# Kernel tuning notes

Measured on AMD Instinct MI355X. Metric: run time of the kernel, lower is better.

The kernel has to match this reference:

```python
"""Two-layer chunk-causal hybrid encoder trunk.

Layer 0 (even): macaron half SwiGLU -> [retention heads | S5 diagonal SSM groups]
  from one combined input projection, concatenated into one output projection
  -> macaron half SwiGLU.
Layer 1 (odd): macaron half SwiGLU -> differential attention (block-causal
  chunk mask, partial rotary) -> macaron half SwiGLU.
Final RMSNorm.

Input  x: (BATCH, SEQ, D_MODEL) float32.
Output  : (BATCH, SEQ, D_MODEL).
"""
import math
import jax, jax.numpy as jnp
from jax import lax

D_MODEL = 2048
BATCH = 16
SEQ = 2048
DEPTH = 2

CHUNK = 64
Q_BLOCK = 128
NORM_EPS = 1e-6
D_FF = ((8 * D_MODEL // 3 + 127) // 128) * 128

RET_WIDTH = D_MODEL // 2
RET_HEADS = 4
RET_HEAD_DIM = RET_WIDTH // RET_HEADS
RET_THETA = 10000.0

SSM_WIDTH = D_MODEL - RET_WIDTH
SSM_GROUP = 16
SSM_GROUPS = SSM_WIDTH // SSM_GROUP
SSM_STATE = 64
DT_MIN = 1e-3
DT_MAX = 1e-1

DIFF_HEAD_DIM = 128
DIFF_HEADS = D_MODEL // (2 * DIFF_HEAD_DIM)
ROPE_THETA = 500000.0
ROPE_FRAC = 4

N_EVEN = (DEPTH + 1) // 2
N_ODD = DEPTH // 2


def rms_norm(x, g):
    xf = x.astype(jnp.float32)
    y = xf * lax.rsqrt(jnp.mean(xf * xf, axis=-1, keepdims=True) + NORM_EPS)
    return (y * g.astype(jnp.float32)).astype(x.dtype)


def head_rms(x):
    xf = x.astype(jnp.float32)
    return (xf * lax.rsqrt(jnp.mean(xf * xf, axis=-1, keepdims=True) + NORM_EPS)).astype(x.dtype)


def swiglu(x, w_gate, w_up, w_down):
    return (jax.nn.silu(x @ w_gate) * (x @ w_up)) @ w_down


def rope_tables(seq, rot_dim, theta):
    inv = 1.0 / (theta ** (jnp.arange(0, rot_dim, 2, dtype=jnp.float32) / rot_dim))
    ang = jnp.arange(seq, dtype=jnp.float32)[:, None] * inv[None, :]
    return jnp.cos(ang), jnp.sin(ang)


def apply_rotary(x, cos, sin):
    half = cos.shape[-1]
    c = cos[:, None, :].astype(x.dtype)
    s = sin[:, None, :].astype(x.dtype)
    x1 = x[..., :half]
    x2 = x[..., half:2 * half]
    return jnp.concatenate([x1 * c - x2 * s, x2 * c + x1 * s, x[..., 2 * half:]], axis=-1)


def retention(q, k, v):
    """Chunkwise-recurrent multi-scale retention. q,k,v: (B, S, H, d).
    Intra-chunk: every frame of the chunk with decay gamma^|n-m|;
    inter-chunk: recurrent state over earlier chunks with decay gamma^(t-j)."""
    b, s, h, d = q.shape
    nc = s // CHUNK
    dt = q.dtype
    log_g = jnp.log(1.0 - 2.0 ** (-5.0 - jnp.arange(h, dtype=jnp.float32)))
    idx = jnp.arange(CHUNK, dtype=jnp.float32)
    intra_decay = jnp.exp(log_g[:, None, None] * jnp.abs(idx[:, None] - idx[None, :])).astype(dt)
    q_decay = jnp.exp(log_g[None, :] * (idx[:, None] + 1.0)).astype(dt)[None, :, :, None]
    k_decay = jnp.exp(log_g[None, :] * (CHUNK - 1.0 - idx[:, None])).astype(dt)[None, :, :, None]
    chunk_decay = jnp.exp(log_g * CHUNK).astype(dt)[None, :, None, None]
    k = k * (d ** -0.5)
    qc = q.reshape(b, nc, CHUNK, h, d)
    kc = k.reshape(b, nc, CHUNK, h, d)
    vc = v.reshape(b, nc, CHUNK, h, d)
    scores = jnp.einsum('bnihd,bnjhd->bnhij', qc, kc) * intra_decay
    intra = jnp.einsum('bnhij,bnjhd->bnihd', scores, vc)

    def step(state, xs):
        q_i, k_i, v_i = xs
        inter = jnp.einsum('bihd,bhde->bihe', q_i * q_decay, state)
        state = state * chunk_decay + jnp.einsum('bjhd,bjhe->bhde', k_i * k_decay, v_i)
        return state, inter

    xs = (jnp.moveaxis(qc, 1, 0), jnp.moveaxis(kc, 1, 0), jnp.moveaxis(vc, 1, 0))
    _, inter = lax.scan(step, jnp.zeros((b, h, d, d), dt), xs)
    out = intra + jnp.moveaxis(inter, 0, 1)
    return out.reshape(b, s, h, d)


def s5_block(u, lam_re, lam_im, log_step, b_re, b_im, c_re, c_im, d_skip, w_glu, b_glu):
    """S5 MIMO diagonal SSM per channel group (ZOH), then GELU + GLU.
    u: (B, S, SSM_WIDTH)."""
    bsz, s, _ = u.shape
    dt = u.dtype
    ug = u.reshape(bsz, s, SSM_GROUPS, SSM_GROUP)
    f32 = jnp.float32
    step = jnp.exp(log_step.astype(f32))[:, None]
    lr = lam_re.astype(f32)
    li = lam_im.astype(f32)
    mag = jnp.exp(lr * step)
    a_re = mag * jnp.cos(li * step)
    a_im = mag * jnp.sin(li * step)
    den = lr * lr + li * li
    nr = a_re - 1.0
    f_re = (nr * lr + a_im * li) / den
    f_im = (a_im * lr - nr * li) / den
    br = b_re.astype(f32)
    bi = b_im.astype(f32)
    bb_re = (f_re[..., None] * br - f_im[..., None] * bi).astype(dt)
    bb_im = (f_re[..., None] * bi + f_im[..., None] * br).astype(dt)
    x_re = jnp.einsum('bsgp,gnp->bsgn', ug, bb_re)
    x_im = jnp.einsum('bsgp,gnp->bsgn', ug, bb_im)
    shape = (1, s, SSM_GROUPS, SSM_STATE)
    a_re_s = jnp.broadcast_to(a_re.astype(dt)[None, None], shape)
    a_im_s = jnp.broadcast_to(a_im.astype(dt)[None, None], shape)

    def combine(left, right):
        ar1, ai1, br1, bi1 = left
        ar2, ai2, br2, bi2 = right
        return (ar1 * ar2 - ai1 * ai2,
                ar1 * ai2 + ai1 * ar2,
                ar2 * br1 - ai2 * bi1 + br2,
                ar2 * bi1 + ai2 * br1 + bi2)

    _, _, h_re, h_im = lax.associative_scan(combine, (a_re_s, a_im_s, x_re, x_im), axis=1)
    y = (jnp.einsum('bsgn,gpn->bsgp', h_re, c_re) - jnp.einsum('bsgn,gpn->bsgp', h_im, c_im))
    y = y.reshape(bsz, s, SSM_WIDTH) + d_skip * u
    z = jax.nn.gelu(y)
    return z * jax.nn.sigmoid(z @ w_glu + b_glu)


def retention_s5_mixer(h, w_in, w_out, lam_re, lam_im, log_step, b_re, b_im, c_re, c_im,
                       d_skip, w_glu, b_glu, ret_cos, ret_sin):
    b, s, _ = h.shape
    proj = h @ w_in
    q, k, v, g, u = jnp.split(proj, [RET_WIDTH, 2 * RET_WIDTH, 3 * RET_WIDTH, 4 * RET_WIDTH], axis=-1)
    q = apply_rotary(q.reshape(b, s, RET_HEADS, RET_HEAD_DIM), ret_cos, ret_sin)
    k = apply_rotary(k.reshape(b, s, RET_HEADS, RET_HEAD_DIM), ret_cos, ret_sin)
    v = v.reshape(b, s, RET_HEADS, RET_HEAD_DIM)
    y_a = head_rms(retention(q, k, v)).reshape(b, s, RET_WIDTH) * jax.nn.silu(g)
    y_b = s5_block(u, lam_re, lam_im, log_step, b_re, b_im, c_re, c_im, d_skip, w_glu, b_glu)
    return jnp.concatenate([y_a, y_b], axis=-1) @ w_out


def diff_attention(h, w_qkv, w_out, lq1, lk1, lq2, lk2, subln, cos, sin, lambda_init):
    b, s, _ = h.shape
    q, k, v = jnp.split(h @ w_qkv, 3, axis=-1)
    q = apply_rotary(q.reshape(b, s, 2 * DIFF_HEADS, DIFF_HEAD_DIM), cos, sin)
    k = apply_rotary(k.reshape(b, s, 2 * DIFF_HEADS, DIFF_HEAD_DIM), cos, sin)
    q = q.reshape(b, s, DIFF_HEADS, 2, DIFF_HEAD_DIM)
    k = k.reshape(b, s, DIFF_HEADS, 2, DIFF_HEAD_DIM)
    v = v.reshape(b, s, DIFF_HEADS, 2 * DIFF_HEAD_DIM)
    f32 = jnp.float32
    lam = (jnp.exp(jnp.sum(lq1.astype(f32) * lk1.astype(f32)))
           - jnp.exp(jnp.sum(lq2.astype(f32) * lk2.astype(f32))) + lambda_init)
    scale = DIFF_HEAD_DIM ** -0.5
    neg = jnp.finfo(f32).min
    outs = []
    for blk in range(s // Q_BLOCK):
        q0 = blk * Q_BLOCK
        kv_end = q0 + Q_BLOCK
        qb = q[:, q0:kv_end]
        kb = k[:, :kv_end]
        vb = v[:, :kv_end]
        sc = jnp.einsum('bqhcd,bkhcd->bhcqk', qb, kb).astype(f32) * scale
        q_chunk = jnp.arange(q0, kv_end) // CHUNK
        k_chunk = jnp.arange(kv_end) // CHUNK
        sc = jnp.where(q_chunk[:, None] >= k_chunk[None, :], sc, neg)
        p = jax.nn.softmax(sc, axis=-1)
        attn = p[:, :, 0] - lam * p[:, :, 1]
        outs.append(jnp.einsum('bhqk,bkhe->bqhe', attn.astype(v.dtype), vb))
    o = jnp.concatenate(outs, axis=1)
    o = rms_norm(o, subln) * (1.0 - lambda_init)
    return o.reshape(b, s, D_MODEL) @ w_out


def setup_inputs(seed: int = 0) -> dict:
    key = jax.random.key(seed)
    ks = jax.random.split(key, 32)
    f32 = jnp.float32
    D = D_MODEL

    def nrm(k, shape, scale):
        return jax.random.normal(k, shape, f32) * scale

    n_idx = jnp.arange(SSM_STATE, dtype=f32)
    return {
        "x": jax.random.normal(ks[0], (BATCH, SEQ, D), f32),
        "ffn_norm": 1.0 + nrm(ks[1], (DEPTH, 2, D), 0.01),
        "ffn_w_gate": nrm(ks[2], (DEPTH, 2, D, D_FF), D ** -0.5),
        "ffn_w_up": nrm(ks[3], (DEPTH, 2, D, D_FF), D ** -0.5),
        "ffn_w_down": nrm(ks[4], (DEPTH, 2, D_FF, D), D_FF ** -0.5),
        "mix_norm": 1.0 + nrm(ks[5], (DEPTH, D), 0.01),
        "ab_w_in": nrm(ks[6], (N_EVEN, D, 4 * RET_WIDTH + SSM_WIDTH), D ** -0.5),
        "ab_w_out": nrm(ks[7], (N_EVEN, RET_WIDTH + SSM_WIDTH, D), (RET_WIDTH + SSM_WIDTH) ** -0.5),
        "ssm_lambda_re": -0.5 + nrm(ks[8], (N_EVEN, SSM_GROUPS, SSM_STATE), 0.01),
        "ssm_lambda_im": math.pi * n_idx + nrm(ks[9], (N_EVEN, SSM_GROUPS, SSM_STATE), 0.01),
        "ssm_log_step": jax.random.uniform(ks[10], (N_EVEN, SSM_GROUPS), f32,
                                           math.log(DT_MIN), math.log(DT_MAX)),
        "ssm_b_re": nrm(ks[11], (N_EVEN, SSM_GROUPS, SSM_STATE, SSM_GROUP), (2 * SSM_GROUP) ** -0.5),
        "ssm_b_im": nrm(ks[12], (N_EVEN, SSM_GROUPS, SSM_STATE, SSM_GROUP), (2 * SSM_GROUP) ** -0.5),
        "ssm_c_re": nrm(ks[13], (N_EVEN, SSM_GROUPS, SSM_GROUP, SSM_STATE), SSM_STATE ** -0.5),
        "ssm_c_im": nrm(ks[14], (N_EVEN, SSM_GROUPS, SSM_GROUP, SSM_STATE), SSM_STATE ** -0.5),
        "ssm_d": nrm(ks[15], (N_EVEN, SSM_WIDTH), 1.0),
        "ssm_w_glu": nrm(ks[16], (N_EVEN, SSM_WIDTH, SSM_WIDTH), SSM_WIDTH ** -0.5),
        "ssm_b_glu": nrm(ks[17], (N_EVEN, SSM_WIDTH), 0.01),
        "c_w_qkv": nrm(ks[18], (N_ODD, D, 3 * D), D ** -0.5),
        "c_w_out": nrm(ks[19], (N_ODD, D, D), D ** -0.5),
        "c_lambda_q1": nrm(ks[20], (N_ODD, DIFF_HEAD_DIM), 0.1),
        "c_lambda_k1": nrm(ks[21], (N_ODD, DIFF_HEAD_DIM), 0.1),
        "c_lambda_q2": nrm(ks[22], (N_ODD, DIFF_HEAD_DIM), 0.1),
        "c_lambda_k2": nrm(ks[23], (N_ODD, DIFF_HEAD_DIM), 0.1),
        "c_subln": 1.0 + nrm(ks[24], (N_ODD, 2 * DIFF_HEAD_DIM), 0.01),
        "final_norm": 1.0 + nrm(ks[25], (D,), 0.01),
    }


def reference(x, ffn_norm, ffn_w_gate, ffn_w_up, ffn_w_down, mix_norm, ab_w_in, ab_w_out,
              ssm_lambda_re, ssm_lambda_im, ssm_log_step, ssm_b_re, ssm_b_im, ssm_c_re, ssm_c_im,
              ssm_d, ssm_w_glu, ssm_b_glu, c_w_qkv, c_w_out, c_lambda_q1, c_lambda_k1,
              c_lambda_q2, c_lambda_k2, c_subln, final_norm):
    s = x.shape[1]
    ret_cos, ret_sin = rope_tables(s, RET_HEAD_DIM, RET_THETA)
    att_cos, att_sin = rope_tables(s, DIFF_HEAD_DIM // ROPE_FRAC, ROPE_THETA)
    h = x
    for layer in range(DEPTH):
        i = layer // 2
        h = h + 0.5 * swiglu(rms_norm(h, ffn_norm[layer, 0]), ffn_w_gate[layer, 0],
                             ffn_w_up[layer, 0], ffn_w_down[layer, 0])
        hn = rms_norm(h, mix_norm[layer])
        if layer % 2 == 0:
            mix = retention_s5_mixer(hn, ab_w_in[i], ab_w_out[i], ssm_lambda_re[i], ssm_lambda_im[i],
                                     ssm_log_step[i], ssm_b_re[i], ssm_b_im[i], ssm_c_re[i],
                                     ssm_c_im[i], ssm_d[i], ssm_w_glu[i], ssm_b_glu[i],
                                     ret_cos, ret_sin)
        else:
            lambda_init = 0.8 - 0.6 * math.exp(-0.3 * layer)
            mix = diff_attention(hn, c_w_qkv[i], c_w_out[i], c_lambda_q1[i], c_lambda_k1[i],
                                 c_lambda_q2[i], c_lambda_k2[i], c_subln[i], att_cos, att_sin,
                                 lambda_init)
        h = h + mix
        h = h + 0.5 * swiglu(rms_norm(h, ffn_norm[layer, 1]), ffn_w_gate[layer, 1],
                             ffn_w_up[layer, 1], ffn_w_down[layer, 1])
    return rms_norm(h, final_norm)
```

## Files before the change

### kernel.hip

```cpp
#include <hip/hip_runtime.h>
#include <hip/hip_cooperative_groups.h>
#include <cstdio>
#include <cstdint>
namespace cg = cooperative_groups;

#define LAS __attribute__((address_space(3)))
typedef unsigned short bf16_t;
typedef short bf16x8 __attribute__((ext_vector_type(8)));
typedef short s16x4 __attribute__((ext_vector_type(4)));
typedef float f32x4 __attribute__((ext_vector_type(4)));
typedef float f32x16 __attribute__((ext_vector_type(16)));
typedef unsigned u32x4 __attribute__((ext_vector_type(4)));
typedef unsigned u32x2 __attribute__((ext_vector_type(2)));

#ifndef MK_PER_PHASE
#define MK_PER_PHASE 0
#endif

constexpr int TT = 32768, SEQ = 2048, DM = 2048, DFF = 5504, NGU = 2 * DFF;
constexpr int PW = 5120, QW = 6144;
constexpr float EPS = 1e-6f;
constexpr float LAMBDA_INIT = 0.35550906759f;
constexpr float QSCALE = 0.08838834764831845f * 1.4426950408889634f;

constexpr size_t MiB = 1u << 20;
constexpr size_t WS_CTL = 0;
constexpr size_t WS_RCOS = 1 * MiB, WS_RSIN = 2 * MiB, WS_ACOS = 3 * MiB, WS_ASIN = 3 * MiB + 128 * 1024, WS_S5A = 3 * MiB + 512 * 1024, WS_S5BB = 4 * MiB;
constexpr size_t WS_W = 8 * MiB;
constexpr size_t SZ_WGU = (size_t)NGU * DM * 2, SZ_WD = (size_t)DM * DFF * 2;
constexpr size_t WS_WGU = WS_W, WS_WD = WS_WGU + 4 * SZ_WGU, WS_WIN = WS_WD + 4 * SZ_WD, WS_WOUT = WS_WIN + (size_t)PW * DM * 2,
                 WS_WGLU = WS_WOUT + (size_t)DM * DM * 2, WS_WQKV = WS_WGLU + (size_t)1024 * 1024 * 2, WS_WCO = WS_WQKV + (size_t)QW * DM * 2,
                 WS_WEND = WS_WCO + (size_t)DM * DM * 2;
constexpr size_t WS_XN = 328 * MiB;
constexpr size_t WS_BIG = 456 * MiB;
constexpr size_t WS_Z = WS_BIG + (size_t)TT * PW * 2;
constexpr size_t WS_END = WS_BIG + (size_t)TT * QW * 2;
static_assert(WS_WEND <= WS_XN && WS_XN + (size_t)TT * DM * 2 <= WS_BIG && WS_Z + (size_t)TT * 1024 * 2 <= WS_END, "ws map");

constexpr int LDS_BYTES = 147456;

namespace pg8 {
constexpr int BM = 256, BK = 64, HALF = 128, HTB = HALF * BK * 2, STAGE_BYTES = 8 * HTB, NXCD = 8, WGM = 8;
__host__ __device__ __forceinline__ int lds_byte(int r, int c) { const int st = (r >> 4) * 2 + (c >> 5), rr = r & 15, cc = c & 31, ob = rr * 64 + cc * 2; return st * 1024 + (ob ^ (((ob >> 9) & 1) << 5)); }
__host__ __device__ __forceinline__ void stage_rc(int b, int& R, int& C) { const int st = b / 1024, sb = b % 1024, swz = sb ^ (((sb >> 9) & 1) << 5); R = (st >> 1) * 16 + swz / 64; C = (st & 1) * 32 + (swz % 64) / 2; }
__host__ __device__ __forceinline__ int perm32(int rho) { const int n = rho >> 4, i = rho & 15; return 8 * (i >> 2) + 4 * n + (i & 3); }
struct Unit { int pm, pn; };
struct Gemm { const bf16_t* A; const bf16_t* Bt; int M, N, K; };
struct StaticOrder {
    int nM, nN, nwg, G, c;
    __host__ __device__ void init(int M, int N, int G_, int c_) { nM = M / BM; nN = N / BM; nwg = nM * nN; G = G_; c = c_; }
    __host__ __device__ bool next(int i, Unit& u) const {
        const long L = (long)i * G + c; if (L >= nwg) return false;
        int wgid = (int)L; { const int q = nwg / NXCD, r = nwg % NXCD, xcd = wgid % NXCD, off = wgid / NXCD; wgid = (xcd < r ? xcd * (q + 1) : r * (q + 1) + (xcd - r) * q) + off; }
        const int nig = WGM * nN, gid = wgid / nig, fm = gid * WGM, gsz = (nM - fm) < WGM ? (nM - fm) : WGM;
        u.pm = fm + ((wgid % nig) % gsz); u.pn = (wgid % nig) / gsz; return true;
    }
    __device__ __forceinline__ void a_ready(const Unit&) const {}
    __device__ __forceinline__ void done(const Unit&) const {}
};
__device__ __forceinline__ unsigned cvt_pk_bf16(float lo, float hi) { unsigned r; asm volatile("v_cvt_pk_bf16_f32 %0, %1, %2" : "=v"(r) : "v"(lo), "v"(hi)); return r; }

template <class Epi, class Sched, bool ALIGN_EPI = false, bool SP2 = false>
__device__ __forceinline__ void gemm_phase(LAS unsigned char* lds, const Gemm g, const Sched& S, const Epi& E) {
    const int tid = threadIdx.x, wid = __builtin_amdgcn_readfirstlane(tid >> 6), lane = tid & 63, wr = wid >> 2, wc = wid & 3, fr = lane & 15, fq = lane >> 4;
    const int K = g.K, nt = K / BK;
    unsigned voffA[2], voffB[2];
#pragma unroll
    for (int i = 0; i < 2; ++i) { int R, C; stage_rc(tid * 16 + i * 8192, R, C); const int Rb = Epi::PERM ? ((R & ~31) + perm32(R & 31)) : R;
        voffA[i] = (unsigned)(R * K + C) * 2u; voffB[i] = (unsigned)(Rb * K + C) * 2u; }
    const size_t kstep = (size_t)(BK * 2);
    const size_t hstep = (size_t)HALF * K * 2;
    const size_t tstep = 2 * hstep;
    const unsigned ldsw = (unsigned)wid * 1024u;
    const int aoff = lds_byte(wr * 64 + fr, fq * 8), boff = lds_byte(wc * 32 + fr, fq * 8);
#define PG8_SA(b, h) (((b) * 2 + (h)) * HTB)
#define PG8_SB(b, h) ((4 + (b) * 2 + (h)) * HTB)
#define PG8_STAGE(bufoff, gbase, voff) do { _Pragma("unroll") for (int _i = 0; _i < 2; ++_i) \
        __builtin_amdgcn_global_load_lds((const unsigned*)((const char*)(gbase) + (voff)[_i]), (LAS unsigned*)(lds + (bufoff) + ldsw + _i * 8192), 16, 0, 0); } while (0)
#define PG8_LDA(dst, b, h) do { _Pragma("unroll") for (int m = 0; m < 4; ++m) _Pragma("unroll") for (int k = 0; k < 2; ++k) dst[m][k] = *(const LAS bf16x8*)(lds + PG8_SA(b, h) + aoff + m * 2048 + k * 1024); } while (0)
#define PG8_LDB(dst, b, h) do { _Pragma("unroll") for (int n = 0; n < 2; ++n) _Pragma("unroll") for (int k = 0; k < 2; ++k) dst[n][k] = *(const LAS bf16x8*)(lds + PG8_SB(b, h) + boff + n * 2048 + k * 1024); } while (0)
#define PG8_MMA(ai, bj, At, Bt) do { __builtin_amdgcn_s_setprio(1); _Pragma("unroll") for (int m = 0; m < 4; ++m) _Pragma("unroll") for (int n = 0; n < 2; ++n) _Pragma("unroll") for (int k = 0; k < 2; ++k) \
        acc[ai][bj][m][n] = __builtin_amdgcn_mfma_f32_16x16x32_bf16(Bt[n][k], At[m][k], acc[ai][bj][m][n], 0, 0, 0); __builtin_amdgcn_s_setprio(0); } while (0)
#define PG8_WAIT_V(n) asm volatile("s_waitcnt vmcnt(" #n ")" ::: "memory")
#define PG8_WAIT_L(n) asm volatile("s_waitcnt lgkmcnt(" #n ")" ::: "memory")
#define PG8_BAR __builtin_amdgcn_s_barrier()
#define PG8_SCHED __builtin_amdgcn_sched_barrier(0)
    Unit cur, nxt; int ui = 0;
    if (!S.next(0, cur)) return;
    f32x4 acc[2][2][4][2];
#pragma unroll
    for (int a = 0; a < 2; ++a)
#pragma unroll
        for (int b = 0; b < 2; ++b)
#pragma unroll
            for (int m = 0; m < 4; ++m)
#pragma unroll
                for (int n = 0; n < 2; ++n) acc[a][b][m][n] = (f32x4){0.f, 0.f, 0.f, 0.f};
    bf16x8 At[4][2], B0[2][2], B1[2][2];
    const char* cA = (const char*)g.A + (size_t)cur.pm * tstep; const char* cB = (const char*)g.Bt + (size_t)cur.pn * tstep;
    S.a_ready(cur);
    if constexpr (SP2) {
        PG8_STAGE(PG8_SB(0, 0), cB, voffB); PG8_STAGE(PG8_SB(0, 1), cB + hstep, voffB); PG8_STAGE(PG8_SA(0, 0), cA, voffA); PG8_STAGE(PG8_SA(0, 1), cA + hstep, voffA);
        if (wr == 1) PG8_BAR;
        PG8_WAIT_V(2); PG8_BAR;
        PG8_STAGE(PG8_SB(1, 0), cB + kstep, voffB); PG8_STAGE(PG8_SA(1, 0), cA + kstep, voffA); PG8_STAGE(PG8_SB(1, 1), cB + hstep + kstep, voffB);
        PG8_WAIT_V(6); PG8_BAR;
    } else {
        PG8_STAGE(PG8_SB(0, 0), cB, voffB); PG8_STAGE(PG8_SA(0, 0), cA, voffA); PG8_STAGE(PG8_SB(0, 1), cB + hstep, voffB); PG8_STAGE(PG8_SA(0, 1), cA + hstep, voffA);
        if (wr == 1) PG8_BAR;
        PG8_WAIT_V(4); PG8_BAR;
        PG8_STAGE(PG8_SB(1, 0), cB + kstep, voffB); PG8_STAGE(PG8_SA(1, 0), cA + kstep, voffA); PG8_STAGE(PG8_SB(1, 1), cB + hstep + kstep, voffB);
        PG8_WAIT_V(6); PG8_BAR;
    }
    for (;;) {
        const bool has_next = S.next(ui + 1, nxt);
        const char* nA = has_next ? (const char*)g.A + (size_t)nxt.pm * tstep : cA; const char* nB = has_next ? (const char*)g.Bt + (size_t)nxt.pn * tstep : cB;
        for (int t = 0; t < nt; t += 2) {
            const bool last = (t == nt - 2);
            const char* a1 = cA + (size_t)(t + 1) * kstep;
            const char* a2 = last ? nA : cA + (size_t)(t + 2) * kstep; const char* b2 = last ? nB : cB + (size_t)(t + 2) * kstep;
            const char* a3 = a2 + kstep; const char* b3 = b2 + kstep;
            if (last && has_next) S.a_ready(nxt);
            if constexpr (SP2) {
            PG8_LDB(B0, 0, 0); PG8_LDB(B1, 0, 1); PG8_SCHED; PG8_LDA(At, 0, 0); PG8_STAGE(PG8_SA(1, 1), a1 + hstep, voffA);
            PG8_WAIT_V(8); PG8_WAIT_L(0); PG8_BAR; PG8_MMA(0, 0, At, B0); PG8_MMA(0, 1, At, B1); PG8_BAR; PG8_SCHED;
            PG8_LDA(At, 0, 1); PG8_STAGE(PG8_SB(0, 0), b2, voffB); PG8_STAGE(PG8_SB(0, 1), b2 + hstep, voffB); PG8_STAGE(PG8_SA(0, 0), a2, voffA);
            PG8_WAIT_V(8); PG8_WAIT_L(0); PG8_BAR; PG8_MMA(1, 0, At, B0); PG8_MMA(1, 1, At, B1); PG8_BAR; PG8_SCHED;
            PG8_LDB(B0, 1, 0); PG8_LDB(B1, 1, 1); PG8_SCHED; PG8_LDA(At, 1, 0); PG8_STAGE(PG8_SA(0, 1), a2 + hstep, voffA);
            PG8_WAIT_V(8); PG8_WAIT_L(0); PG8_BAR; PG8_MMA(0, 0, At, B0); PG8_MMA(0, 1, At, B1); PG8_BAR; PG8_SCHED;
            PG8_LDA(At, 1, 1); PG8_STAGE(PG8_SB(1, 0), b3, voffB); PG8_STAGE(PG8_SB(1, 1), b3 + hstep, voffB); PG8_STAGE(PG8_SA(1, 0), a3, voffA);
            PG8_WAIT_V(8); PG8_WAIT_L(0); PG8_BAR; PG8_MMA(1, 0, At, B0); PG8_MMA(1, 1, At, B1); PG8_BAR; PG8_SCHED;
            } else {
            PG8_LDB(B0, 0, 0); PG8_SCHED; PG8_LDA(At, 0, 0); PG8_STAGE(PG8_SA(1, 1), a1 + hstep, voffA);
            PG8_WAIT_L(8); PG8_BAR; PG8_WAIT_L(0); PG8_MMA(0, 0, At, B0); PG8_BAR; PG8_SCHED;
            PG8_LDB(B1, 0, 1); PG8_STAGE(PG8_SB(0, 0), b2, voffB);
            PG8_BAR; PG8_WAIT_L(0); PG8_MMA(0, 1, At, B1); PG8_BAR;
            PG8_LDA(At, 0, 1); PG8_STAGE(PG8_SA(0, 0), a2, voffA);
            PG8_BAR; PG8_WAIT_L(0); PG8_MMA(1, 0, At, B0); PG8_BAR; PG8_SCHED;
            PG8_STAGE(PG8_SB(0, 1), b2 + hstep, voffB);
            PG8_WAIT_V(6); PG8_BAR; PG8_MMA(1, 1, At, B1); PG8_BAR;
            PG8_LDB(B0, 1, 0); PG8_SCHED; PG8_LDA(At, 1, 0); PG8_STAGE(PG8_SA(0, 1), a2 + hstep, voffA);
            PG8_WAIT_L(8); PG8_BAR; PG8_WAIT_L(0); PG8_MMA(0, 0, At, B0); PG8_BAR; PG8_SCHED;
            PG8_LDB(B1, 1, 1); PG8_STAGE(PG8_SB(1, 0), b3, voffB);
            PG8_BAR; PG8_WAIT_L(0); PG8_MMA(0, 1, At, B1); PG8_BAR;
            PG8_LDA(At, 1, 1); PG8_STAGE(PG8_SA(1, 0), a3, voffA);
            PG8_BAR; PG8_WAIT_L(0); PG8_MMA(1, 0, At, B0); PG8_BAR; PG8_SCHED;
            PG8_STAGE(PG8_SB(1, 1), b3 + hstep, voffB);
            PG8_WAIT_V(6); PG8_BAR; PG8_MMA(1, 1, At, B1); PG8_BAR;
            }
        }
        if constexpr (ALIGN_EPI) { if (wr == 0) PG8_BAR; }
        if constexpr (!Epi::AFTER_DRAIN) { E(acc, cur, wr, wc, fr, fq); S.done(cur); }
        if (!has_next) break;
#pragma unroll
        for (int a = 0; a < 2; ++a)
#pragma unroll
            for (int b = 0; b < 2; ++b)
#pragma unroll
                for (int m = 0; m < 4; ++m)
#pragma unroll
                    for (int n = 0; n < 2; ++n) acc[a][b][m][n] = (f32x4){0.f, 0.f, 0.f, 0.f};
        cur = nxt; cA = nA; cB = nB; ++ui;
        if constexpr (ALIGN_EPI) { if (wr == 1) PG8_BAR; }
    }
    PG8_WAIT_V(0);
    if constexpr (!ALIGN_EPI) { if (wr == 0) PG8_BAR; }
    PG8_BAR;
#undef PG8_SA
#undef PG8_SB
#undef PG8_STAGE
#undef PG8_LDA
#undef PG8_LDB
#undef PG8_MMA
#undef PG8_WAIT_V
#undef PG8_WAIT_L
#undef PG8_BAR
#undef PG8_SCHED
}
}

__device__ __forceinline__ unsigned f2bf(float f) { unsigned u = __builtin_bit_cast(unsigned, f); return (u + 0x7fffu + ((u >> 16) & 1u)) >> 16; }
__device__ __forceinline__ unsigned pk2(float lo, float hi) { return f2bf(lo) | (f2bf(hi) << 16); }
__device__ __forceinline__ float bf2f(unsigned short b) { return __builtin_bit_cast(float, (unsigned)b << 16); }
__device__ __forceinline__ float bflo(unsigned w) { return __builtin_bit_cast(float, w << 16); }
__device__ __forceinline__ float bfhi(unsigned w) { return __builtin_bit_cast(float, w & 0xffff0000u); }
__device__ __forceinline__ float fast_sigmoid(float x) { return __builtin_amdgcn_rcpf(1.0f + __builtin_amdgcn_exp2f(-1.4426950408889634f * x)); }
__device__ __forceinline__ float silu_f(float x) { return x * fast_sigmoid(x); }
__device__ __forceinline__ float gelu_tanh_f(float y) { return y * fast_sigmoid(1.5957691216057308f * (y + 0.044715f * y * y * y)); }
__device__ __forceinline__ float wave_sum(float v) {
#pragma unroll
    for (int o = 1; o < 64; o <<= 1) v += __shfl_xor(v, o);
    return v;
}
__device__ __forceinline__ void sincos_d(double a, double& s, double& c) {
    const double k = rint(a * 0.15915494309189535);
    const double r = fma(-k, 6.283185307179586, a), r2 = r * r;
    double ts = r, tc = 1.0; s = r; c = 1.0;
    for (int n = 1; n <= 13; ++n) { tc *= -r2 / (double)((2 * n - 1) * (2 * n)); c += tc; ts *= -r2 / (double)((2 * n) * (2 * n + 1)); s += ts; }
}

using pg8::Unit; using pg8::cvt_pk_bf16;
struct EpiSwiglu {
    static constexpr bool PERM = true, AFTER_DRAIN = false;
    bf16_t* O; int ldo;
    __device__ __forceinline__ void operator()(const f32x4 (&acc)[2][2][4][2], const Unit& u, int wr, int wc, int fr, int fq) const {
        const int row0 = u.pm * 256 + wr * 64 + fr, col0 = u.pn * 128 + wc * 32 + 8 * fq;
#pragma unroll
        for (int ai = 0; ai < 2; ++ai)
#pragma unroll
            for (int m = 0; m < 4; ++m) {
                bf16_t* rowp = O + (size_t)(row0 + ai * 128 + m * 16) * ldo + col0;
                const f32x4 g0 = acc[ai][0][m][0], g1 = acc[ai][0][m][1], u0 = acc[ai][1][m][0], u1 = acc[ai][1][m][1];
                u32x4 w;
                w.x = cvt_pk_bf16(silu_f(g0[0]) * u0[0], silu_f(g0[1]) * u0[1]); w.y = cvt_pk_bf16(silu_f(g0[2]) * u0[2], silu_f(g0[3]) * u0[3]);
                w.z = cvt_pk_bf16(silu_f(g1[0]) * u1[0], silu_f(g1[1]) * u1[1]); w.w = cvt_pk_bf16(silu_f(g1[2]) * u1[2], silu_f(g1[3]) * u1[3]);
                *(u32x4*)rowp = w;
            }
    }
};
struct EpiResid {
    static constexpr bool PERM = false, AFTER_DRAIN = false;
    const float* base; float* out; int ldc; float scale;
    __device__ __forceinline__ void operator()(const f32x4 (&acc)[2][2][4][2], const Unit& u, int wr, int wc, int fr, int fq) const {
        const int col0 = u.pn * 256 + wc * 32 + 4 * fq;
#pragma unroll
        for (int ai = 0; ai < 2; ++ai)
#pragma unroll
            for (int m = 0; m < 4; ++m) {
                const size_t off = (size_t)(u.pm * 256 + ai * 128 + wr * 64 + m * 16 + fr) * ldc + col0;
#pragma unroll
                for (int bj = 0; bj < 2; ++bj)
#pragma unroll
                    for (int n = 0; n < 2; ++n) { const f32x4 b = *(const f32x4*)(base + off + bj * 128 + n * 16); *(f32x4*)(out + off + bj * 128 + n * 16) = b + acc[ai][bj][m][n] * scale; }
            }
    }
};
struct EpiWin {
    static constexpr bool PERM = true, AFTER_DRAIN = false;
    bf16_t* O; const float* cs; const float* sn;
    __device__ __forceinline__ void operator()(const f32x4 (&acc)[2][2][4][2], const Unit& u, int wr, int wc, int fr, int fq) const {
        const int row0 = u.pm * 256 + wr * 64 + fr, col0 = u.pn * 256 + wc * 32 + 8 * fq;
        const bool rot = u.pn < 8;
#pragma unroll
        for (int ai = 0; ai < 2; ++ai)
#pragma unroll
            for (int m = 0; m < 4; ++m) {
                const int row = row0 + ai * 128 + m * 16;
                f32x4 a0 = acc[ai][0][m][0], a1 = acc[ai][0][m][1], b0 = acc[ai][1][m][0], b1 = acc[ai][1][m][1];
                if (rot) {
                    const int pos = row & (SEQ - 1);
                    const float* cp = cs + pos * 128 + wc * 32 + 8 * fq; const float* sp = sn + pos * 128 + wc * 32 + 8 * fq;
                    const f32x4 c0 = *(const f32x4*)cp, c1 = *(const f32x4*)(cp + 4), s0 = *(const f32x4*)sp, s1 = *(const f32x4*)(sp + 4);
                    const f32x4 na0 = a0 * c0 - b0 * s0, nb0 = b0 * c0 + a0 * s0, na1 = a1 * c1 - b1 * s1, nb1 = b1 * c1 + a1 * s1;
                    a0 = na0; b0 = nb0; a1 = na1; b1 = nb1;
                }
                bf16_t* rowp = O + (size_t)row * PW + col0;
                u32x4 w; w.x = cvt_pk_bf16(a0[0], a0[1]); w.y = cvt_pk_bf16(a0[2], a0[3]); w.z = cvt_pk_bf16(a1[0], a1[1]); w.w = cvt_pk_bf16(a1[2], a1[3]);
                *(u32x4*)rowp = w;
                u32x4 v; v.x = cvt_pk_bf16(b0[0], b0[1]); v.y = cvt_pk_bf16(b0[2], b0[3]); v.z = cvt_pk_bf16(b1[0], b1[1]); v.w = cvt_pk_bf16(b1[2], b1[3]);
                *(u32x4*)(rowp + 128) = v;
            }
    }
};
struct EpiQkv {
    static constexpr bool PERM = false, AFTER_DRAIN = false;
    bf16_t* O; const float* cs; const float* sn;
    __device__ __forceinline__ void operator()(const f32x4 (&acc)[2][2][4][2], const Unit& u, int wr, int wc, int fr, int fq) const {
        const int col0 = u.pn * 256 + wc * 32 + 4 * fq;
        const bool rot = (u.pn < 16) && (wc == 0);
        const float sc = (u.pn < 8) ? QSCALE : 1.0f;
#pragma unroll
        for (int ai = 0; ai < 2; ++ai)
#pragma unroll
            for (int m = 0; m < 4; ++m) {
                const int row = u.pm * 256 + ai * 128 + wr * 64 + m * 16 + fr;
                f32x4 c = (f32x4){1.f, 1.f, 1.f, 1.f}, s = (f32x4){0.f, 0.f, 0.f, 0.f};
                if (rot) { const int pos = row & (SEQ - 1); c = *(const f32x4*)(cs + pos * 16 + 4 * fq); s = *(const f32x4*)(sn + pos * 16 + 4 * fq); }
#pragma unroll
                for (int bj = 0; bj < 2; ++bj) {
                    const f32x4 x0 = acc[ai][bj][m][0], x1 = acc[ai][bj][m][1];
                    const f32x4 n0 = (x0 * c - x1 * s) * sc, n1 = (x1 * c + x0 * s) * sc;
                    bf16_t* p = O + (size_t)row * QW + col0 + bj * 128;
                    u32x2 w0; w0.x = cvt_pk_bf16(n0[0], n0[1]); w0.y = cvt_pk_bf16(n0[2], n0[3]); *(u32x2*)p = w0;
                    u32x2 w1; w1.x = cvt_pk_bf16(n1[0], n1[1]); w1.y = cvt_pk_bf16(n1[2], n1[3]); *(u32x2*)(p + 16) = w1;
                }
            }
    }
};
struct EpiGlu {
    static constexpr bool PERM = true, AFTER_DRAIN = false;
    const bf16_t* Z; const float* bias; bf16_t* Y;
    __device__ __forceinline__ void operator()(const f32x4 (&acc)[2][2][4][2], const Unit& u, int wr, int wc, int fr, int fq) const {
        const int row0 = u.pm * 256 + wr * 64 + fr, col0 = u.pn * 256 + wc * 32 + 8 * fq;
#pragma unroll
        for (int bj = 0; bj < 2; ++bj) {
            const f32x4 bv0 = *(const f32x4*)(bias + col0 + bj * 128), bv1 = *(const f32x4*)(bias + col0 + bj * 128 + 4);
#pragma unroll
            for (int ai = 0; ai < 2; ++ai)
#pragma unroll
                for (int m = 0; m < 4; ++m) {
                    const int row = row0 + ai * 128 + m * 16;
                    const u32x4 zz = *(const u32x4*)(Z + (size_t)row * 1024 + col0 + bj * 128);
                    const f32x4 v0 = acc[ai][bj][m][0] + bv0, v1 = acc[ai][bj][m][1] + bv1;
                    u32x4 w;
                    w.x = cvt_pk_bf16(bflo(zz.x) * fast_sigmoid(v0[0]), bfhi(zz.x) * fast_sigmoid(v0[1]));
                    w.y = cvt_pk_bf16(bflo(zz.y) * fast_sigmoid(v0[2]), bfhi(zz.y) * fast_sigmoid(v0[3]));
                    w.z = cvt_pk_bf16(bflo(zz.z) * fast_sigmoid(v1[0]), bfhi(zz.z) * fast_sigmoid(v1[1]));
                    w.w = cvt_pk_bf16(bflo(zz.w) * fast_sigmoid(v1[2]), bfhi(zz.w) * fast_sigmoid(v1[3]));
                    *(u32x4*)(Y + (size_t)row * DM + 1024 + col0 + bj * 128) = w;
                }
        }
    }
};

template <class Epi>
__device__ __forceinline__ void run_gemm(LAS unsigned char* lds, const bf16_t* A, const bf16_t* Bt, int M, int N, int K, const Epi& E) {
    pg8::Gemm g{A, Bt, M, N, K}; pg8::StaticOrder S; S.init(M, N, (int)gridDim.x, (int)blockIdx.x);
    pg8::gemm_phase<Epi, pg8::StaticOrder, true, true>(lds, g, S, E);
}

__device__ __forceinline__ void conv_matrix(const float* __restrict__ W, bf16_t* __restrict__ WT, int K, int N, int mode, LAS float* scr, int gw, int NGW, int lane) {
    const int nblk = N / 32, nitems = (K / 64) * nblk;
    for (int item = gw; item < nitems; item += NGW) {
        const int kb = item / nblk, nb = item % nblk, k0 = 64 * kb, n0 = 32 * nb;
#pragma unroll 8
        for (int i = 0; i < 32; ++i) { const int kk = 2 * i + (lane >> 5); scr[kk * 33 + (lane & 31)] = W[(size_t)(k0 + kk) * N + n0 + (lane & 31)]; }
        asm volatile("s_waitcnt lgkmcnt(0)" ::: "memory");
        const int c = lane & 7;
        const int rbase = (mode == 0) ? n0 : ((n0 >> 7) * 256 + (n0 & 127) + (mode == 2 ? 128 : 0));
#pragma unroll
        for (int j = 0; j < 4; ++j) { const int n = (lane >> 3) + 8 * j; const LAS float* s = scr + (8 * c) * 33 + n;
            u32x4 o; o.x = pk2(s[0 * 33], s[1 * 33]); o.y = pk2(s[2 * 33], s[3 * 33]); o.z = pk2(s[4 * 33], s[5 * 33]); o.w = pk2(s[6 * 33], s[7 * 33]);
            *(u32x4*)(WT + (size_t)(rbase + n) * K + k0 + 8 * c) = o; }
        asm volatile("s_waitcnt lgkmcnt(0)" ::: "memory");
    }
}

template <bool TO_BF16>
__device__ __forceinline__ void rmsnorm_phase(const float* in, const float* __restrict__ g, bf16_t* outb, float* outf, int gw, int NGW, int lane) {
    f32x4 gv[8];
#pragma unroll
    for (int j = 0; j < 8; ++j) gv[j] = ((const f32x4*)g)[lane + 64 * j];
    for (int row = gw; row < TT; row += NGW) {
        const f32x4* xr = (const f32x4*)(in + (size_t)row * DM) + lane;
        f32x4 v[8]; float ss = 0.f;
#pragma unroll
        for (int j = 0; j < 8; ++j) { v[j] = xr[64 * j]; ss += (v[j][0] * v[j][0] + v[j][1] * v[j][1]) + (v[j][2] * v[j][2] + v[j][3] * v[j][3]); }
        const float rs = 1.0f / sqrtf(wave_sum(ss) * (1.0f / DM) + EPS);
#pragma unroll
        for (int j = 0; j < 8; ++j) {
            const f32x4 y = v[j] * rs * gv[j];
            if constexpr (TO_BF16) { u32x2 w; w.x = pk2(y[0], y[1]); w.y = pk2(y[2], y[3]); *((u32x2*)(outb + (size_t)row * DM) + lane + 64 * j) = w; }
            else { *((f32x4*)(outf + (size_t)row * DM) + lane + 64 * j) = y; }
        }
    }
}

__device__ __forceinline__ void tables_phase(unsigned char* ws, const float* const* in_unused, const float* lam_re, const float* lam_im, const float* log_step, const float* b_re, const float* b_im,
                                             const float* lq1, const float* lk1, const float* lq2, const float* lk2, int gtid, int NT_) {
    float* rcos = (float*)(ws + WS_RCOS); float* rsin = (float*)(ws + WS_RSIN); float* acos_ = (float*)(ws + WS_ACOS); float* asin_ = (float*)(ws + WS_ASIN);
    float* s5a = (float*)(ws + WS_S5A); float* s5bb = (float*)(ws + WS_S5BB);
    for (int i = gtid; i < SEQ * 128; i += NT_) {
        const int pos = i >> 7, f = i & 127;
        const float inv = (float)exp2(-((double)(2 * f) / 256.0) * 13.287712379549449);
        const float ang = (float)pos * inv; double s, c; sincos_d((double)ang, s, c); rcos[i] = (float)c; rsin[i] = (float)s;
    }
    for (int i = gtid; i < SEQ * 16; i += NT_) {
        const int pos = i >> 4, f = i & 15;
        const float inv = (float)exp2(-((double)(2 * f) / 32.0) * 18.931568569324174);
        const float ang = (float)pos * inv; double s, c; sincos_d((double)ang, s, c); acos_[i] = (float)c; asin_[i] = (float)s;
    }
    for (int i = gtid; i < 64 * 64; i += NT_) {
        const int g = i >> 6;
        const double step = exp((double)log_step[g]), lr = (double)lam_re[i], li = (double)lam_im[i];
        const double mag = exp(lr * step); double s, c; sincos_d(li * step, s, c);
        const double are = mag * c, aim = mag * s, den = lr * lr + li * li, nr = are - 1.0;
        const double fre = (nr * lr + aim * li) / den, fim = (aim * lr - nr * li) / den;
        s5a[2 * i] = (float)are; s5a[2 * i + 1] = (float)aim;
        for (int p = 0; p < 16; ++p) { const double br = (double)b_re[i * 16 + p], bi = (double)b_im[i * 16 + p];
            s5bb[(size_t)i * 32 + p] = (float)(fre * br - fim * bi); s5bb[(size_t)i * 32 + 16 + p] = (float)(fre * bi + fim * br); }
    }
    if (gtid == 0) { float s1 = 0.f, s2 = 0.f; for (int i = 0; i < 128; ++i) { s1 += lq1[i] * lk1[i]; s2 += lq2[i] * lk2[i]; }
        ((float*)(ws + WS_CTL))[0] = expf(s1) - expf(s2) + LAMBDA_INIT; }
}

__device__ __forceinline__ void s5_phase(LAS unsigned char* lds, const unsigned char* ws, const bf16_t* proj, const float* c_re, const float* c_im, const float* dskip, bf16_t* z,
                                         int vcu, int G, int wave, int lane) {
    if (wave >= 4) return;
    const float* s5a = (const float*)(ws + WS_S5A); const float* s5bb = (const float*)(ws + WS_S5BB);
    LAS bf16_t* Hc = (LAS bf16_t*)(lds + wave * 8704);
    const int fr = lane & 15, fq = lane >> 4;
    for (int seq = vcu * 4 + wave; seq < 1024; seq += G * 4) {
        const int b = seq >> 6, g = seq & 63, n = lane;
        float bbre[16], bbim[16];
#pragma unroll
        for (int p = 0; p < 16; ++p) { bbre[p] = s5bb[(size_t)(g * 64 + n) * 32 + p]; bbim[p] = s5bb[(size_t)(g * 64 + n) * 32 + 16 + p]; }
        const float are = s5a[2 * (g * 64 + n)], aim = s5a[2 * (g * 64 + n) + 1];
        bf16x8 cf[4];
#pragma unroll
        for (int ks = 0; ks < 4; ++ks) { u32x4 w; unsigned* wp = (unsigned*)&w;
#pragma unroll
            for (int j2 = 0; j2 < 4; ++j2) { float v[2];
#pragma unroll
                for (int e = 0; e < 2; ++e) { const int k = 32 * ks + 8 * fq + 2 * j2 + e; v[e] = (k < 64) ? c_re[(size_t)(g * 16 + fr) * 64 + k] : -c_im[(size_t)(g * 16 + fr) * 64 + (k - 64)]; }
                wp[j2] = pk2(v[0], v[1]); }
            cf[ks] = __builtin_bit_cast(bf16x8, w); }
        const float dsk = dskip[g * 16 + fr];
        float hre = 0.f, him = 0.f;
        for (int ch = 0; ch < SEQ / 32; ++ch) {
            const size_t row0 = (size_t)b * SEQ + ch * 32;
            const bf16_t* up = proj + (row0 + (lane & 31)) * PW + 4096 + g * 16;
            const u32x4 ua = *(const u32x4*)up, ub = *(const u32x4*)(up + 8);
            float uf[16];
            uf[0] = bflo(ua.x); uf[1] = bfhi(ua.x); uf[2] = bflo(ua.y); uf[3] = bfhi(ua.y); uf[4] = bflo(ua.z); uf[5] = bfhi(ua.z); uf[6] = bflo(ua.w); uf[7] = bfhi(ua.w);
            uf[8] = bflo(ub.x); uf[9] = bfhi(ub.x); uf[10] = bflo(ub.y); uf[11] = bfhi(ub.y); uf[12] = bflo(ub.z); uf[13] = bfhi(ub.z); uf[14] = bflo(ub.w); uf[15] = bfhi(ub.w);
#pragma unroll
            for (int k = 0; k < 32; ++k) {
                float xr = 0.f, xi = 0.f;
#pragma unroll
                for (int p = 0; p < 16; ++p) { const float su = __builtin_bit_cast(float, __builtin_amdgcn_readlane(__builtin_bit_cast(int, uf[p]), k)); xr = fmaf(su, bbre[p], xr); xi = fmaf(su, bbim[p], xi); }
                const float nr = are * hre - aim * him + xr, ni = are * him + aim * hre + xi; hre = nr; him = ni;
                Hc[k * 136 + n] = (bf16_t)f2bf(hre); Hc[k * 136 + 64 + n] = (bf16_t)f2bf(him);
            }
#pragma unroll
            for (int sb = 0; sb < 2; ++sb) {
                f32x4 y = (f32x4){0.f, 0.f, 0.f, 0.f};
#pragma unroll
                for (int ks = 0; ks < 4; ++ks) { const bf16x8 hf = *(const LAS bf16x8*)(Hc + (16 * sb + fr) * 136 + 32 * ks + 8 * fq); y = __builtin_amdgcn_mfma_f32_16x16x32_bf16(hf, cf[ks], y, 0, 0, 0); }
#pragma unroll
                for (int i = 0; i < 4; ++i) { const size_t row = row0 + 16 * sb + 4 * fq + i;
                    const float uu = bf2f(proj[row * PW + 4096 + g * 16 + fr]); const float yy = y[i] + dsk * uu;
                    z[row * 1024 + g * 16 + fr] = (bf16_t)f2bf(gelu_tanh_f(yy)); }
            }
        }
    }
}

#define MF32(a, b, c) __builtin_amdgcn_mfma_f32_32x32x16_bf16((a), (b), (c), 0, 0, 0)
#define AT_WAITV(n) asm volatile("s_waitcnt vmcnt(" #n ")" ::: "memory")
#define AT_BAR() asm volatile("s_waitcnt lgkmcnt(0)\n\ts_barrier" ::: "memory")
__device__ __forceinline__ s16x4 vtr(const LAS unsigned char* p) { typedef short v4i16_t __attribute__((ext_vector_type(4))); return __builtin_bit_cast(s16x4, __builtin_amdgcn_ds_read_tr16_b64_v4i16((LAS v4i16_t*)p)); }
__device__ __forceinline__ int crow(int i, int h) { return (i & 3) + 8 * (i >> 2) + 4 * h; }

template <int MODE>
__device__ __forceinline__ void attn_unit(LAS unsigned char* lds, const bf16_t* src, const int pitch, const int kcol, const int vcol, const int b, const int h, const int ub,
                                          bf16_t* outp, const bf16_t* gsrc, const float* subln, const float lam) {
    constexpr int NKS = MODE ? 8 : 16, NDB = 4, ROWS = MODE ? 64 : 128;
    const int tid = threadIdx.x, lane = tid & 63, r = lane & 31, hh = lane >> 5;
    const int wid = __builtin_amdgcn_readfirstlane(tid >> 6);
    const int rg = MODE ? (wid & 1) : (wid & 3), vh = MODE ? ((wid >> 1) & 1) : (wid >> 2), cc = MODE ? (wid >> 2) : 0;
    const size_t rowbase = (size_t)b * SEQ; const int q0 = ub * ROWS, NT = MODE ? (ub + 1) : (2 * ub + 2);
    const int qrow = q0 + rg * 32 + r;
    AT_WAITV(0);
#define AT_ISSUE(t, buf) do { const bf16_t* gk_ = src + (rowbase + (size_t)(t) * 64) * pitch; \
        _Pragma("unroll") for (int i_ = 0; i_ < 4; ++i_) { const int c_ = wid * 4 + i_; const int row_ = c_ * 2 + hh; \
            const bf16_t* pk_ = gk_ + (size_t)row_ * pitch + kcol + ((r ^ (row_ & 15)) << 3); \
            __builtin_amdgcn_global_load_lds((const unsigned*)pk_, (LAS unsigned*)(lds + (buf) * 65536 + c_ * 1024), 16, 0, 0); \
            const bf16_t* pv_ = gk_ + (size_t)row_ * pitch + vcol + ((r ^ ((row_ & 3) << 2)) << 3); \
            __builtin_amdgcn_global_load_lds((const unsigned*)pv_, (LAS unsigned*)(lds + (buf) * 65536 + 32768 + c_ * 1024), 16, 0, 0); } } while (0)
    AT_ISSUE(0, 0);
    bf16x8 qf[NKS];
    { const bf16_t* qp = src + (rowbase + qrow) * pitch + h * 256 + cc * 128 + 8 * hh;
#pragma unroll
      for (int d0 = 0; d0 < NKS; ++d0) qf[d0] = *(const bf16x8*)(qp + 16 * d0); }
    f32x16 O[NDB];
#pragma unroll
    for (int db = 0; db < NDB; ++db)
#pragma unroll
        for (int i = 0; i < 16; ++i) O[db][i] = 0.f;
    float mrun = -1e30f, lrun = 0.f;
    const float lgam = __builtin_log2f(1.0f - __builtin_amdgcn_exp2f(-5.0f - (float)h));
    const int r15 = r & 15;
    const int kunit0 = cc * 16;
    const int q4 = (lane & 15) >> 2, p4 = lane & 3, blk16 = (lane >> 4) & 1;
    const int vlane = (4 * hh + q4) * 512 + ((2 * blk16 + (p4 >> 1)) << 4) + 8 * (p4 & 1);
    for (int t = 0; t < NT; ++t) {
        if (t + 1 < NT) { AT_ISSUE(t + 1, (t + 1) & 1); AT_WAITV(8); } else { AT_WAITV(0); }
        AT_BAR();
        const bool active = MODE ? true : !(t == NT - 1 && rg < 2);
        if (active) {
            const LAS unsigned char* Kb = lds + (t & 1) * 65536; const LAS unsigned char* Vb = Kb + 32768;
            int r15v = r15, q4v = q4 << 2; asm volatile("" : "+v"(r15v), "+v"(q4v));
            bf16x8 pf[4];
            if constexpr (MODE) {
                f32x16 p0, p1;
#pragma unroll
                for (int i = 0; i < 16; ++i) { p0[i] = 0.f; p1[i] = 0.f; }
                { const LAS unsigned char* kr0 = Kb + r * 512; const LAS unsigned char* kr1 = Kb + (32 + r) * 512;
#pragma unroll
                  for (int d0 = 0; d0 < NKS; ++d0) { const int uo = ((kunit0 + 2 * d0 + hh) ^ r15v) << 4;
                      const bf16x8 k0 = *(const LAS bf16x8*)(kr0 + uo); const bf16x8 k1 = *(const LAS bf16x8*)(kr1 + uo);
                      p0 = MF32(k0, qf[d0], p0); p1 = MF32(k1, qf[d0], p1);
                      if ((d0 & 3) == 3) __builtin_amdgcn_sched_barrier(0); } }
                float rm = p0[0];
#pragma unroll
                for (int i = 0; i < 16; ++i) { rm = fmaxf(rm, p0[i]); rm = fmaxf(rm, p1[i]); }
                rm = fmaxf(rm, __shfl_xor(rm, 32));
                if (__any(rm > mrun + 8.0f)) {
                    const float mn = fmaxf(mrun, rm); const float al = __builtin_amdgcn_exp2f(mrun - mn); lrun *= al; mrun = mn;
#pragma unroll
                    for (int db = 0; db < NDB; ++db) O[db] = O[db] * al;
                }
                float sum = 0.f;
#pragma unroll
                for (int i = 0; i < 16; ++i) { p0[i] = __builtin_amdgcn_exp2f(p0[i] - mrun); p1[i] = __builtin_amdgcn_exp2f(p1[i] - mrun); sum += p0[i] + p1[i]; }
                lrun += sum;
                u32x4 w;
                w.x = cvt_pk_bf16(p0[0], p0[1]); w.y = cvt_pk_bf16(p0[2], p0[3]); w.z = cvt_pk_bf16(p0[4], p0[5]); w.w = cvt_pk_bf16(p0[6], p0[7]); pf[0] = __builtin_bit_cast(bf16x8, w);
                w.x = cvt_pk_bf16(p0[8], p0[9]); w.y = cvt_pk_bf16(p0[10], p0[11]); w.z = cvt_pk_bf16(p0[12], p0[13]); w.w = cvt_pk_bf16(p0[14], p0[15]); pf[1] = __builtin_bit_cast(bf16x8, w);
                w.x = cvt_pk_bf16(p1[0], p1[1]); w.y = cvt_pk_bf16(p1[2], p1[3]); w.z = cvt_pk_bf16(p1[4], p1[5]); w.w = cvt_pk_bf16(p1[6], p1[7]); pf[2] = __builtin_bit_cast(bf16x8, w);
                w.x = cvt_pk_bf16(p1[8], p1[9]); w.y = cvt_pk_bf16(p1[10], p1[11]); w.z = cvt_pk_bf16(p1[12], p1[13]); w.w = cvt_pk_bf16(p1[14], p1[15]); pf[3] = __builtin_bit_cast(bf16x8, w);
            } else {
#pragma unroll
                for (int blk = 0; blk < 2; ++blk) {
                    f32x16 p;
#pragma unroll
                    for (int i = 0; i < 16; ++i) p[i] = 0.f;
                    const LAS unsigned char* kr = Kb + (32 * blk + r) * 512;
#pragma unroll
                    for (int d0 = 0; d0 < NKS; ++d0) { const int uo = ((2 * d0 + hh) ^ r15v) << 4;
                        const bf16x8 k0 = *(const LAS bf16x8*)(kr + uo); p = MF32(k0, qf[d0], p);
                        if ((d0 & 3) == 3) __builtin_amdgcn_sched_barrier(0); }
                    const int kb = t * 64 + 32 * blk + 4 * hh;
#pragma unroll
                    for (int i = 0; i < 16; ++i) { const int kv = kb + (i & 3) + 8 * (i >> 2);
                        p[i] *= __builtin_amdgcn_exp2f(lgam * fabsf((float)(qrow - kv)) - 4.0f); }
                    u32x4 w;
                    w.x = cvt_pk_bf16(p[0], p[1]); w.y = cvt_pk_bf16(p[2], p[3]); w.z = cvt_pk_bf16(p[4], p[5]); w.w = cvt_pk_bf16(p[6], p[7]); pf[2 * blk] = __builtin_bit_cast(bf16x8, w);
                    w.x = cvt_pk_bf16(p[8], p[9]); w.y = cvt_pk_bf16(p[10], p[11]); w.z = cvt_pk_bf16(p[12], p[13]); w.w = cvt_pk_bf16(p[14], p[15]); pf[2 * blk + 1] = __builtin_bit_cast(bf16x8, w);
                    __builtin_amdgcn_sched_barrier(0);
                }
            }
            const LAS unsigned char* vb = Vb + vlane;
            __builtin_amdgcn_sched_barrier(0);
#pragma unroll
            for (int db = 0; db < NDB; ++db) {
                const int dunit = vh * 16 + 4 * db;
                const LAS unsigned char* vp = vb + ((dunit ^ q4v) << 4);
#pragma unroll
                for (int ks = 0; ks < 4; ++ks) {
                    const int kvb = 32 * (ks >> 1) + 16 * (ks & 1);
                    const s16x4 lo = vtr(vp + kvb * 512), hi = vtr(vp + (kvb + 8) * 512);
                    const bf16x8 vf = __builtin_shufflevector(lo, hi, 0, 1, 2, 3, 4, 5, 6, 7);
                    O[db] = MF32(vf, pf[ks], O[db]);
                }
                __builtin_amdgcn_sched_barrier(0);
            }
        }
        AT_BAR();
    }
    const size_t orow = rowbase + qrow;
    LAS float* SS = (LAS float*)(lds + 131072);
    if constexpr (MODE) {
        const float l = lrun + __shfl_xor(lrun, 32); const float inv = 1.0f / l;
        LAS float* X = (LAS float*)(lds + (wid & 3) * 16384);
        if (cc == 1) {
#pragma unroll
            for (int db = 0; db < NDB; ++db)
#pragma unroll
                for (int i = 0; i < 16; ++i) X[(db * 16 + i) * 64 + lane] = O[db][i] * inv;
        }
        AT_BAR();
        float ss = 0.f;
        if (cc == 0) {
#pragma unroll
            for (int db = 0; db < NDB; ++db)
#pragma unroll
                for (int i = 0; i < 16; ++i) { const float o = O[db][i] * inv - lam * X[(db * 16 + i) * 64 + lane]; O[db][i] = o; ss += o * o; }
        }
        ss += __shfl_xor(ss, 32);
        if (hh == 0) SS[wid * 32 + r] = ss;
        AT_BAR();
        if (cc == 0) {
            ss += SS[(wid ^ 2) * 32 + r];
            const float rs = (1.0f - LAMBDA_INIT) / sqrtf(ss * (1.0f / 256.0f) + EPS);
            bf16_t* op = outp + orow * DM + h * 256 + vh * 128 + 4 * hh;
            const float* slp = subln + vh * 128 + 4 * hh;
#pragma unroll
            for (int db = 0; db < NDB; ++db)
#pragma unroll
                for (int i4 = 0; i4 < 4; ++i4) { const int d = 32 * db + 8 * i4;
                    const f32x4 sl = *(const f32x4*)(slp + d);
                    u32x2 w; w.x = cvt_pk_bf16(O[db][4 * i4] * rs * sl[0], O[db][4 * i4 + 1] * rs * sl[1]); w.y = cvt_pk_bf16(O[db][4 * i4 + 2] * rs * sl[2], O[db][4 * i4 + 3] * rs * sl[3]);
                    *(u32x2*)(op + d) = w; }
        }
        AT_BAR();
    } else {
        float ss = 0.f;
#pragma unroll
        for (int db = 0; db < NDB; ++db)
#pragma unroll
            for (int i = 0; i < 16; ++i) ss += O[db][i] * O[db][i];
        ss += __shfl_xor(ss, 32);
        if (hh == 0) SS[wid * 32 + r] = ss;
        AT_BAR();
        ss += SS[(wid ^ 4) * 32 + r];
        const float rs = 1.0f / sqrtf(ss * (1.0f / 256.0f) + EPS);
        const bf16_t* gp = gsrc + orow * PW + 3072 + h * 256 + vh * 128 + 4 * hh;
        bf16_t* op = outp + orow * DM + h * 256 + vh * 128 + 4 * hh;
#pragma unroll
        for (int db = 0; db < NDB; ++db)
#pragma unroll
            for (int i4 = 0; i4 < 4; ++i4) { const int d = 32 * db + 8 * i4;
                const u32x2 gg = *(const u32x2*)(gp + d);
                u32x2 w; w.x = cvt_pk_bf16(O[db][4 * i4] * rs * silu_f(bflo(gg.x)), O[db][4 * i4 + 1] * rs * silu_f(bfhi(gg.x)));
                w.y = cvt_pk_bf16(O[db][4 * i4 + 2] * rs * silu_f(bflo(gg.y)), O[db][4 * i4 + 3] * rs * silu_f(bfhi(gg.y)));
                *(u32x2*)(op + d) = w; }
        AT_BAR();
    }
#undef AT_ISSUE
}

template <int MODE>
__device__ __forceinline__ void attn_phase(LAS unsigned char* lds, const bf16_t* src, int pitch, int kcol0, int vcol0, int nheads, bf16_t* outp, const bf16_t* gsrc, const float* subln, float lam, int vcu, int G) {
    constexpr int NU = MODE ? 32 : 16;
    const int npairs = 16 * nheads * (NU / 2);
    for (int pr = vcu; pr < npairs; pr += G) {
        const int bh = pr / (NU / 2), p = pr % (NU / 2), b = bh / nheads, h = bh % nheads;
        attn_unit<MODE>(lds, src, pitch, kcol0 + h * 256, vcol0 + h * 256, b, h, NU - 1 - p, outp, gsrc, subln, lam);
        attn_unit<MODE>(lds, src, pitch, kcol0 + h * 256, vcol0 + h * 256, b, h, p, outp, gsrc, subln, lam);
    }
}

struct Params { const float* in[26]; float* out; unsigned char* ws; int lo, hi; };
constexpr int NPHASE = 22;

__global__ void __launch_bounds__(512) fwd_megakernel(Params P) {
    extern __shared__ __attribute__((aligned(16))) unsigned char lds_raw[];
    LAS unsigned char* lds = (LAS unsigned char*)lds_raw;
    const int tid = threadIdx.x, lane = tid & 63, wave = __builtin_amdgcn_readfirstlane(tid >> 6);
    const int G = gridDim.x, bx = blockIdx.x;
    const int vcu = (G % 8 == 0) ? (bx % 8) * (G / 8) + bx / 8 : bx;
    const int gw = vcu * 8 + wave, NGW = G * 8;
    unsigned char* ws = P.ws;
    float* out = P.out;
    bf16_t* Wgu = (bf16_t*)(ws + WS_WGU); bf16_t* Wd = (bf16_t*)(ws + WS_WD); bf16_t* Win = (bf16_t*)(ws + WS_WIN); bf16_t* Wout = (bf16_t*)(ws + WS_WOUT);
    bf16_t* Wglu = (bf16_t*)(ws + WS_WGLU); bf16_t* Wqkv = (bf16_t*)(ws + WS_WQKV); bf16_t* Wco = (bf16_t*)(ws + WS_WCO);
    bf16_t* XN = (bf16_t*)(ws + WS_XN); bf16_t* BIG = (bf16_t*)(ws + WS_BIG); bf16_t* ZB = (bf16_t*)(ws + WS_Z);
    const float* x = P.in[0]; const float* ffn_norm = P.in[1]; const float* mix_norm = P.in[5];
#if MK_PER_PHASE
#define SYNC(k) do { } while (0)
#else
    cg::grid_group grid = cg::this_grid();
#define SYNC(k) do { if (P.lo <= (k) && (k) + 1 < P.hi) grid.sync(); } while (0)
#endif
#define IN(k) (P.lo <= (k) && (k) < P.hi)

    if (IN(0)) {
        LAS float* scr = (LAS float*)(lds + wave * 16384);
        const size_t gsz = (size_t)DM * DFF;
#pragma unroll 1
        for (int i = 0; i < 4; ++i) {
            conv_matrix(P.in[2] + i * gsz, Wgu + (size_t)i * NGU * DM, DM, DFF, 1, scr, gw, NGW, lane);
            conv_matrix(P.in[3] + i * gsz, Wgu + (size_t)i * NGU * DM, DM, DFF, 2, scr, gw, NGW, lane);
            conv_matrix(P.in[4] + i * gsz, Wd + (size_t)i * DM * DFF, DFF, DM, 0, scr, gw, NGW, lane);
        }
        conv_matrix(P.in[6], Win, DM, PW, 0, scr, gw, NGW, lane);
        conv_matrix(P.in[7], Wout, DM, DM, 0, scr, gw, NGW, lane);
        conv_matrix(P.in[16], Wglu, 1024, 1024, 0, scr, gw, NGW, lane);
        conv_matrix(P.in[18], Wqkv, DM, QW, 0, scr, gw, NGW, lane);
        conv_matrix(P.in[19], Wco, DM, DM, 0, scr, gw, NGW, lane);
        tables_phase(ws, nullptr, P.in[8], P.in[9], P.in[10], P.in[11], P.in[12], P.in[20], P.in[21], P.in[22], P.in[23], vcu * 512 + tid, G * 512);
        rmsnorm_phase<true>(x, ffn_norm, XN, nullptr, gw, NGW, lane);
    }
    SYNC(0);
    if (IN(1)) run_gemm(lds, XN, Wgu, TT, NGU, DM, EpiSwiglu{BIG, DFF});
    SYNC(1);
    if (IN(2)) run_gemm(lds, BIG, Wd, TT, DM, DFF, EpiResid{x, out, DM, 0.5f});
    SYNC(2);
    if (IN(3)) rmsnorm_phase<true>(out, mix_norm, XN, nullptr, gw, NGW, lane);
    SYNC(3);
    if (IN(4)) run_gemm(lds, XN, Win, TT, PW, DM, EpiWin{BIG, (const float*)(ws + WS_RCOS), (const float*)(ws + WS_RSIN)});
    SYNC(4);
    if (IN(5)) {
#ifndef NO_A0
        attn_phase<0>(lds, BIG, PW, 1024, 2048, 4, XN, BIG, nullptr, 0.f, vcu, G);
#endif
#ifndef NO_S5
        s5_phase(lds, ws, BIG, P.in[13], P.in[14], P.in[15], ZB, vcu, G, wave, lane);
#endif
    }
    SYNC(5);
    if (IN(6)) run_gemm(lds, ZB, Wglu, TT, 1024, 1024, EpiGlu{ZB, P.in[17], XN});
    SYNC(6);
    if (IN(7)) run_gemm(lds, XN, Wout, TT, DM, DM, EpiResid{out, out, DM, 1.0f});
    SYNC(7);
    if (IN(8)) rmsnorm_phase<true>(out, ffn_norm + DM, XN, nullptr, gw, NGW, lane);
    SYNC(8);
    if (IN(9)) run_gemm(lds, XN, Wgu + (size_t)1 * NGU * DM, TT, NGU, DM, EpiSwiglu{BIG, DFF});
    SYNC(9);
    if (IN(10)) run_gemm(lds, BIG, Wd + (size_t)1 * DM * DFF, TT, DM, DFF, EpiResid{out, out, DM, 0.5f});
    SYNC(10);
    if (IN(11)) rmsnorm_phase<true>(out, ffn_norm + 2 * DM, XN, nullptr, gw, NGW, lane);
    SYNC(11);
    if (IN(12)) run_gemm(lds, XN, Wgu + (size_t)2 * NGU * DM, TT, NGU, DM, EpiSwiglu{BIG, DFF});
    SYNC(12);
    if (IN(13)) run_gemm(lds, BIG, Wd + (size_t)2 * DM * DFF, TT, DM, DFF, EpiResid{out, out, DM, 0.5f});
    SYNC(13);
    if (IN(14)) rmsnorm_phase<true>(out, mix_norm + DM, XN, nullptr, gw, NGW, lane);
    SYNC(14);
    if (IN(15)) run_gemm(lds, XN, Wqkv, TT, QW, DM, EpiQkv{BIG, (const float*)(ws + WS_ACOS), (const float*)(ws + WS_ASIN)});
    SYNC(15);
#ifndef NO_A1
    if (IN(16)) { const float lam = ((const float*)(ws + WS_CTL))[0]; attn_phase<1>(lds, BIG, QW, 2048, 4096, 8, XN, nullptr, P.in[24], lam, vcu, G); }
#endif
    SYNC(16);
    if (IN(17)) run_gemm(lds, XN, Wco, TT, DM, DM, EpiResid{out, out, DM, 1.0f});
    SYNC(17);
    if (IN(18)) rmsnorm_phase<true>(out, ffn_norm + 3 * DM, XN, nullptr, gw, NGW, lane);
    SYNC(18);
    if (IN(19)) run_gemm(lds, XN, Wgu + (size_t)3 * NGU * DM, TT, NGU, DM, EpiSwiglu{BIG, DFF});
    SYNC(19);
    if (IN(20)) run_gemm(lds, BIG, Wd + (size_t)3 * DM * DFF, TT, DM, DFF, EpiResid{out, out, DM, 0.5f});
    SYNC(20);
    if (IN(21)) rmsnorm_phase<false>(out, P.in[25], nullptr, out, gw, NGW, lane);
#undef IN
#undef SYNC
}

extern "C" void kernel_launch(void* const* d_in, const int* in_sizes, int n_in, void* d_out, int out_size, void* d_ws, size_t ws_size, hipStream_t stream) {
    static int grid = 0;
    if (grid == 0) {
        if (n_in != 26 || out_size != TT * DM || ws_size < WS_END) { fprintf(stderr, "kernel_launch: unexpected shapes (n_in %d, out %d, ws %zu < %zu)\n", n_in, out_size, ws_size, (size_t)WS_END); grid = -1; return; }
        int dev = 0, cus = 0, per_cu = 0;
        hipGetDevice(&dev); hipDeviceGetAttribute(&cus, hipDeviceAttributeMultiprocessorCount, dev);
        if (hipFuncSetAttribute((const void*)fwd_megakernel, hipFuncAttributeMaxDynamicSharedMemorySize, LDS_BYTES) != hipSuccess) { fprintf(stderr, "kernel_launch: hipFuncSetAttribute failed\n"); grid = -1; return; }
        if (hipOccupancyMaxActiveBlocksPerMultiprocessor(&per_cu, (const void*)fwd_megakernel, 512, LDS_BYTES) != hipSuccess || per_cu < 1) { fprintf(stderr, "kernel_launch: occupancy query says %d\n", per_cu); per_cu = 1; }
        (void)hipGetLastError();
        grid = cus * per_cu;
        fprintf(stderr, "kernel_launch: grid %d (cus %d x %d)\n", grid, cus, per_cu);
    }
    if (grid < 0) return;
    Params p{};
    for (int i = 0; i < 26; ++i) p.in[i] = (const float*)d_in[i];
    p.out = (float*)d_out; p.ws = (unsigned char*)d_ws;
#if MK_PER_PHASE
    for (int k = 0; k < NPHASE; ++k) { p.lo = k; p.hi = k + 1; hipLaunchKernelGGL(fwd_megakernel, dim3(grid), dim3(512), LDS_BYTES, stream, p); }
#else
    p.lo = 0; p.hi = NPHASE;
    void* args[] = {&p};
    hipError_t e = hipLaunchCooperativeKernel((const void*)fwd_megakernel, dim3(grid), dim3(512), args, LDS_BYTES, stream);
    if (e != hipSuccess) fprintf(stderr, "cooperative launch failed: %s (grid %d)\n", hipGetErrorString(e), grid);
#endif
}
```

Measured before the change: 11.49 ms.

## Fold RMSNorm into GEMM epilogues via atomic row sum-of-squares and bf16 residual

```diff
diff --git a/kernel.hip b/kernel.hip
--- a/kernel.hip
+++ b/kernel.hip
@@ -6,6 +6,8 @@
 
 #define LAS __attribute__((address_space(3)))
 typedef unsigned short bf16_t;
+typedef unsigned long long u64_t;
+constexpr float SSQ_FIX = 16777216.0f, SSQ_INV = 1.0f / 16777216.0f;
 typedef short bf16x8 __attribute__((ext_vector_type(8)));
 typedef short s16x4 __attribute__((ext_vector_type(4)));
 typedef float f32x4 __attribute__((ext_vector_type(4)));
@@ -34,7 +36,9 @@
 constexpr size_t WS_XN = 328 * MiB;
 constexpr size_t WS_BIG = 456 * MiB;
 constexpr size_t WS_Z = WS_BIG + (size_t)TT * PW * 2;
-constexpr size_t WS_END = WS_BIG + (size_t)TT * QW * 2;
+constexpr size_t WS_YC = WS_BIG + (size_t)TT * QW * 2;
+constexpr size_t WS_END = WS_YC + (size_t)TT * DM * 2;
+constexpr size_t WS_SSQ = 5 * MiB;
 static_assert(WS_WEND <= WS_XN && WS_XN + (size_t)TT * DM * 2 <= WS_BIG && WS_Z + (size_t)TT * 1024 * 2 <= WS_END, "ws map");
 
 constexpr int LDS_BYTES = 147456;
@@ -61,7 +65,7 @@
 __device__ __forceinline__ unsigned cvt_pk_bf16(float lo, float hi) { unsigned r; asm volatile("v_cvt_pk_bf16_f32 %0, %1, %2" : "=v"(r) : "v"(lo), "v"(hi)); return r; }
 
 template <class Epi, class Sched, bool ALIGN_EPI = false, bool SP2 = false>
-__device__ __forceinline__ void gemm_phase(LAS unsigned char* lds, const Gemm g, const Sched& S, const Epi& E) {
+__device__ __forceinline__ void gemm_phase(LAS unsigned char* lds, const Gemm g, const Sched S, const Epi E) {
     const int tid = threadIdx.x, wid = __builtin_amdgcn_readfirstlane(tid >> 6), lane = tid & 63, wr = wid >> 2, wc = wid & 3, fr = lane & 15, fq = lane >> 4;
     const int K = g.K, nt = K / BK;
     unsigned voffA[2], voffB[2];
@@ -202,15 +206,22 @@
 using pg8::Unit; using pg8::cvt_pk_bf16;
 struct EpiSwiglu {
     static constexpr bool PERM = true, AFTER_DRAIN = false;
-    bf16_t* O; int ldo;
+    bf16_t* O; int ldo; const u64_t* ssq;
     __device__ __forceinline__ void operator()(const f32x4 (&acc)[2][2][4][2], const Unit& u, int wr, int wc, int fr, int fq) const {
         const int row0 = u.pm * 256 + wr * 64 + fr, col0 = u.pn * 128 + wc * 32 + 8 * fq;
+        float rsv[2][4];
 #pragma unroll
         for (int ai = 0; ai < 2; ++ai)
 #pragma unroll
+            for (int m = 0; m < 4; ++m) rsv[ai][m] = (float)ssq[row0 + ai * 128 + m * 16] * SSQ_INV;
+#pragma unroll
+        for (int ai = 0; ai < 2; ++ai)
+#pragma unroll
             for (int m = 0; m < 4; ++m) {
-                bf16_t* rowp = O + (size_t)(row0 + ai * 128 + m * 16) * ldo + col0;
-                const f32x4 g0 = acc[ai][0][m][0], g1 = acc[ai][0][m][1], u0 = acc[ai][1][m][0], u1 = acc[ai][1][m][1];
+                const int row = row0 + ai * 128 + m * 16;
+                const float rs = __builtin_amdgcn_rsqf(rsv[ai][m] * (1.0f / DM) + EPS);
+                bf16_t* rowp = O + (size_t)row * ldo + col0;
+                const f32x4 g0 = acc[ai][0][m][0] * rs, g1 = acc[ai][0][m][1] * rs, u0 = acc[ai][1][m][0] * rs, u1 = acc[ai][1][m][1] * rs;
                 u32x4 w;
                 w.x = cvt_pk_bf16(silu_f(g0[0]) * u0[0], silu_f(g0[1]) * u0[1]); w.y = cvt_pk_bf16(silu_f(g0[2]) * u0[2], silu_f(g0[3]) * u0[3]);
                 w.z = cvt_pk_bf16(silu_f(g1[0]) * u1[0], silu_f(g1[1]) * u1[1]); w.w = cvt_pk_bf16(silu_f(g1[2]) * u1[2], silu_f(g1[3]) * u1[3]);
@@ -218,64 +229,97 @@
             }
     }
 };
-struct EpiResid {
+template <bool BASE_F32, bool OUT_F32, int SCALE> struct EpiResid {
     static constexpr bool PERM = false, AFTER_DRAIN = false;
-    const float* base; float* out; int ldc; float scale;
+    const float* basef; float* outf; bf16_t* xb; u64_t* ssq;
     __device__ __forceinline__ void operator()(const f32x4 (&acc)[2][2][4][2], const Unit& u, int wr, int wc, int fr, int fq) const {
         const int col0 = u.pn * 256 + wc * 32 + 4 * fq;
-#pragma unroll
-        for (int ai = 0; ai < 2; ++ai)
+        constexpr float sc = (SCALE == 2 ? 0.0f : SCALE == 1 ? 0.5f : 1.0f);
+#pragma unroll
+        for (int ai = 0; ai < 2; ++ai) {
+            f32x4 pre[4][2][2];
+#pragma unroll
+            for (int m = 0; m < 4; ++m) { const size_t off = (size_t)(u.pm * 256 + ai * 128 + wr * 64 + m * 16 + fr) * DM + col0;
+#pragma unroll
+                for (int bj = 0; bj < 2; ++bj)
+#pragma unroll
+                    for (int n = 0; n < 2; ++n) {
+                        if constexpr (BASE_F32) pre[m][bj][n] = *(const f32x4*)(basef + off + bj * 128 + n * 16);
+                        else { const u32x2 w = *(const u32x2*)(xb + off + bj * 128 + n * 16); pre[m][bj][n] = (f32x4){bflo(w.x), bfhi(w.x), bflo(w.y), bfhi(w.y)}; } } }
 #pragma unroll
             for (int m = 0; m < 4; ++m) {
-                const size_t off = (size_t)(u.pm * 256 + ai * 128 + wr * 64 + m * 16 + fr) * ldc + col0;
+                const int row = u.pm * 256 + ai * 128 + wr * 64 + m * 16 + fr;
+                const size_t off = (size_t)row * DM + col0;
+                float sq = 0.f;
 #pragma unroll
                 for (int bj = 0; bj < 2; ++bj)
 #pragma unroll
-                    for (int n = 0; n < 2; ++n) { const f32x4 b = *(const f32x4*)(base + off + bj * 128 + n * 16); *(f32x4*)(out + off + bj * 128 + n * 16) = b + acc[ai][bj][m][n] * scale; }
-            }
+                    for (int n = 0; n < 2; ++n) { const f32x4 v = pre[m][bj][n] + acc[ai][bj][m][n] * sc;
+                        if constexpr (OUT_F32) *(f32x4*)(outf + off + bj * 128 + n * 16) = v;
+                        else { u32x2 w; w.x = cvt_pk_bf16(v[0], v[1]); w.y = cvt_pk_bf16(v[2], v[3]); *(u32x2*)(xb + off + bj * 128 + n * 16) = w;
+                               sq += (v[0] * v[0] + v[1] * v[1]) + (v[2] * v[2] + v[3] * v[3]); } }
+                if constexpr (!OUT_F32 && SCALE != 2) { sq += __shfl_xor(sq, 16); sq += __shfl_xor(sq, 32); if (fq == 0) atomicAdd(ssq + row, (u64_t)(sq * SSQ_FIX)); }
+            }
+        }
     }
 };
 struct EpiWin {
     static constexpr bool PERM = true, AFTER_DRAIN = false;
-    bf16_t* O; const float* cs; const float* sn;
+    bf16_t* O; const float* cs; const float* sn; const u64_t* ssq;
     __device__ __forceinline__ void operator()(const f32x4 (&acc)[2][2][4][2], const Unit& u, int wr, int wc, int fr, int fq) const {
         const int row0 = u.pm * 256 + wr * 64 + fr, col0 = u.pn * 256 + wc * 32 + 8 * fq;
         const bool rot = u.pn < 8;
+        float rsv[2][4];
 #pragma unroll
         for (int ai = 0; ai < 2; ++ai)
+#pragma unroll
+            for (int m = 0; m < 4; ++m) rsv[ai][m] = (float)ssq[row0 + ai * 128 + m * 16] * SSQ_INV;
+#pragma unroll
+        for (int ai = 0; ai < 2; ++ai) {
+            f32x4 cc[4][2], sv[4][2];
+#pragma unroll
+            for (int m = 0; m < 4; ++m) {
+                if (rot) { const int pos = (row0 + ai * 128 + m * 16) & (SEQ - 1);
+                    const float* cp = cs + pos * 128 + wc * 32 + 8 * fq; const float* sp = sn + pos * 128 + wc * 32 + 8 * fq;
+                    cc[m][0] = *(const f32x4*)cp; cc[m][1] = *(const f32x4*)(cp + 4); sv[m][0] = *(const f32x4*)sp; sv[m][1] = *(const f32x4*)(sp + 4); }
+                else { cc[m][0] = cc[m][1] = (f32x4){1.f, 1.f, 1.f, 1.f}; sv[m][0] = sv[m][1] = (f32x4){0.f, 0.f, 0.f, 0.f}; }
+            }
 #pragma unroll
             for (int m = 0; m < 4; ++m) {
                 const int row = row0 + ai * 128 + m * 16;
-                f32x4 a0 = acc[ai][0][m][0], a1 = acc[ai][0][m][1], b0 = acc[ai][1][m][0], b1 = acc[ai][1][m][1];
-                if (rot) {
-                    const int pos = row & (SEQ - 1);
-                    const float* cp = cs + pos * 128 + wc * 32 + 8 * fq; const float* sp = sn + pos * 128 + wc * 32 + 8 * fq;
-                    const f32x4 c0 = *(const f32x4*)cp, c1 = *(const f32x4*)(cp + 4), s0 = *(const f32x4*)sp, s1 = *(const f32x4*)(sp + 4);
-                    const f32x4 na0 = a0 * c0 - b0 * s0, nb0 = b0 * c0 + a0 * s0, na1 = a1 * c1 - b1 * s1, nb1 = b1 * c1 + a1 * s1;
-                    a0 = na0; b0 = nb0; a1 = na1; b1 = nb1;
-                }
+                const float rs = __builtin_amdgcn_rsqf(rsv[ai][m] * (1.0f / DM) + EPS);
+                const f32x4 a0 = acc[ai][0][m][0] * rs, a1 = acc[ai][0][m][1] * rs, b0 = acc[ai][1][m][0] * rs, b1 = acc[ai][1][m][1] * rs;
+                const f32x4 na0 = a0 * cc[m][0] - b0 * sv[m][0], nb0 = b0 * cc[m][0] + a0 * sv[m][0], na1 = a1 * cc[m][1] - b1 * sv[m][1], nb1 = b1 * cc[m][1] + a1 * sv[m][1];
                 bf16_t* rowp = O + (size_t)row * PW + col0;
-                u32x4 w; w.x = cvt_pk_bf16(a0[0], a0[1]); w.y = cvt_pk_bf16(a0[2], a0[3]); w.z = cvt_pk_bf16(a1[0], a1[1]); w.w = cvt_pk_bf16(a1[2], a1[3]);
+                u32x4 w; w.x = cvt_pk_bf16(na0[0], na0[1]); w.y = cvt_pk_bf16(na0[2], na0[3]); w.z = cvt_pk_bf16(na1[0], na1[1]); w.w = cvt_pk_bf16(na1[2], na1[3]);
                 *(u32x4*)rowp = w;
-                u32x4 v; v.x = cvt_pk_bf16(b0[0], b0[1]); v.y = cvt_pk_bf16(b0[2], b0[3]); v.z = cvt_pk_bf16(b1[0], b1[1]); v.w = cvt_pk_bf16(b1[2], b1[3]);
+                u32x4 v; v.x = cvt_pk_bf16(nb0[0], nb0[1]); v.y = cvt_pk_bf16(nb0[2], nb0[3]); v.z = cvt_pk_bf16(nb1[0], nb1[1]); v.w = cvt_pk_bf16(nb1[2], nb1[3]);
                 *(u32x4*)(rowp + 128) = v;
             }
+        }
     }
 };
 struct EpiQkv {
     static constexpr bool PERM = false, AFTER_DRAIN = false;
-    bf16_t* O; const float* cs; const float* sn;
+    bf16_t* O; const float* cs; const float* sn; const u64_t* ssq;
     __device__ __forceinline__ void operator()(const f32x4 (&acc)[2][2][4][2], const Unit& u, int wr, int wc, int fr, int fq) const {
         const int col0 = u.pn * 256 + wc * 32 + 4 * fq;
         const bool rot = (u.pn < 16) && (wc == 0);
-        const float sc = (u.pn < 8) ? QSCALE : 1.0f;
+        const float sc0 = (u.pn < 8) ? QSCALE : 1.0f;
+        float rsv[2][4]; f32x4 cv[2][4], sv[2][4];
+#pragma unroll
+        for (int ai = 0; ai < 2; ++ai)
+#pragma unroll
+            for (int m = 0; m < 4; ++m) { const int row = u.pm * 256 + ai * 128 + wr * 64 + m * 16 + fr; rsv[ai][m] = (float)ssq[row] * SSQ_INV;
+                if (rot) { const int pos = row & (SEQ - 1); cv[ai][m] = *(const f32x4*)(cs + pos * 16 + 4 * fq); sv[ai][m] = *(const f32x4*)(sn + pos * 16 + 4 * fq); }
+                else { cv[ai][m] = (f32x4){1.f, 1.f, 1.f, 1.f}; sv[ai][m] = (f32x4){0.f, 0.f, 0.f, 0.f}; } }
 #pragma unroll
         for (int ai = 0; ai < 2; ++ai)
 #pragma unroll
             for (int m = 0; m < 4; ++m) {
                 const int row = u.pm * 256 + ai * 128 + wr * 64 + m * 16 + fr;
-                f32x4 c = (f32x4){1.f, 1.f, 1.f, 1.f}, s = (f32x4){0.f, 0.f, 0.f, 0.f};
-                if (rot) { const int pos = row & (SEQ - 1); c = *(const f32x4*)(cs + pos * 16 + 4 * fq); s = *(const f32x4*)(sn + pos * 16 + 4 * fq); }
+                const float sc = sc0 * __builtin_amdgcn_rsqf(rsv[ai][m] * (1.0f / DM) + EPS);
+                const f32x4 c = cv[ai][m], s = sv[ai][m];
 #pragma unroll
                 for (int bj = 0; bj < 2; ++bj) {
                     const f32x4 x0 = acc[ai][bj][m][0], x1 = acc[ai][bj][m][1];
@@ -295,18 +339,23 @@
 #pragma unroll
         for (int bj = 0; bj < 2; ++bj) {
             const f32x4 bv0 = *(const f32x4*)(bias + col0 + bj * 128), bv1 = *(const f32x4*)(bias + col0 + bj * 128 + 4);
+            u32x4 zz[2][4];
+#pragma unroll
+            for (int ai = 0; ai < 2; ++ai)
+#pragma unroll
+                for (int m = 0; m < 4; ++m) zz[ai][m] = *(const u32x4*)(Z + (size_t)(row0 + ai * 128 + m * 16) * 1024 + col0 + bj * 128);
 #pragma unroll
             for (int ai = 0; ai < 2; ++ai)
 #pragma unroll
                 for (int m = 0; m < 4; ++m) {
                     const int row = row0 + ai * 128 + m * 16;
-                    const u32x4 zz = *(const u32x4*)(Z + (size_t)row * 1024 + col0 + bj * 128);
+                    const u32x4 z4 = zz[ai][m];
                     const f32x4 v0 = acc[ai][bj][m][0] + bv0, v1 = acc[ai][bj][m][1] + bv1;
                     u32x4 w;
-                    w.x = cvt_pk_bf16(bflo(zz.x) * fast_sigmoid(v0[0]), bfhi(zz.x) * fast_sigmoid(v0[1]));
-                    w.y = cvt_pk_bf16(bflo(zz.y) * fast_sigmoid(v0[2]), bfhi(zz.y) * fast_sigmoid(v0[3]));
-                    w.z = cvt_pk_bf16(bflo(zz.z) * fast_sigmoid(v1[0]), bfhi(zz.z) * fast_sigmoid(v1[1]));
-                    w.w = cvt_pk_bf16(bflo(zz.w) * fast_sigmoid(v1[2]), bfhi(zz.w) * fast_sigmoid(v1[3]));
+                    w.x = cvt_pk_bf16(bflo(z4.x) * fast_sigmoid(v0[0]), bfhi(z4.x) * fast_sigmoid(v0[1]));
+                    w.y = cvt_pk_bf16(bflo(z4.y) * fast_sigmoid(v0[2]), bfhi(z4.y) * fast_sigmoid(v0[3]));
+                    w.z = cvt_pk_bf16(bflo(z4.z) * fast_sigmoid(v1[0]), bfhi(z4.z) * fast_sigmoid(v1[1]));
+                    w.w = cvt_pk_bf16(bflo(z4.w) * fast_sigmoid(v1[2]), bfhi(z4.w) * fast_sigmoid(v1[3]));
                     *(u32x4*)(Y + (size_t)row * DM + 1024 + col0 + bj * 128) = w;
                 }
         }
@@ -314,17 +363,17 @@
 };
 
 template <class Epi>
-__device__ __forceinline__ void run_gemm(LAS unsigned char* lds, const bf16_t* A, const bf16_t* Bt, int M, int N, int K, const Epi& E) {
+__device__ __forceinline__ void run_gemm(LAS unsigned char* lds, const bf16_t* A, const bf16_t* Bt, int M, int N, int K, const Epi E) {
     pg8::Gemm g{A, Bt, M, N, K}; pg8::StaticOrder S; S.init(M, N, (int)gridDim.x, (int)blockIdx.x);
     pg8::gemm_phase<Epi, pg8::StaticOrder, true, true>(lds, g, S, E);
 }
 
-__device__ __forceinline__ void conv_matrix(const float* __restrict__ W, bf16_t* __restrict__ WT, int K, int N, int mode, LAS float* scr, int gw, int NGW, int lane) {
+__device__ __forceinline__ void conv_matrix(const float* __restrict__ W, bf16_t* __restrict__ WT, int K, int N, int mode, const float* __restrict__ gain, LAS float* scr, int gw, int NGW, int lane) {
     const int nblk = N / 32, nitems = (K / 64) * nblk;
     for (int item = gw; item < nitems; item += NGW) {
         const int kb = item / nblk, nb = item % nblk, k0 = 64 * kb, n0 = 32 * nb;
 #pragma unroll 8
-        for (int i = 0; i < 32; ++i) { const int kk = 2 * i + (lane >> 5); scr[kk * 33 + (lane & 31)] = W[(size_t)(k0 + kk) * N + n0 + (lane & 31)]; }
+        for (int i = 0; i < 32; ++i) { const int kk = 2 * i + (lane >> 5); const float gk = gain ? gain[k0 + kk] : 1.0f; scr[kk * 33 + (lane & 31)] = W[(size_t)(k0 + kk) * N + n0 + (lane & 31)] * gk; }
         asm volatile("s_waitcnt lgkmcnt(0)" ::: "memory");
         const int c = lane & 7;
         const int rbase = (mode == 0) ? n0 : ((n0 >> 7) * 256 + (n0 & 127) + (mode == 2 ? 128 : 0));
@@ -353,6 +402,19 @@
             if constexpr (TO_BF16) { u32x2 w; w.x = pk2(y[0], y[1]); w.y = pk2(y[2], y[3]); *((u32x2*)(outb + (size_t)row * DM) + lane + 64 * j) = w; }
             else { *((f32x4*)(outf + (size_t)row * DM) + lane + 64 * j) = y; }
         }
+    }
+}
+
+__device__ __forceinline__ void cast_phase(const float* in, bf16_t* outb, u64_t* ssq, int gw, int NGW, int lane) {
+    for (int row = gw; row < TT; row += NGW) {
+        const f32x4* xr = (const f32x4*)(in + (size_t)row * DM) + lane;
+        f32x4 v[8]; float ss = 0.f;
+#pragma unroll
+        for (int j = 0; j < 8; ++j) { v[j] = xr[64 * j]; ss += (v[j][0] * v[j][0] + v[j][1] * v[j][1]) + (v[j][2] * v[j][2] + v[j][3] * v[j][3]); }
+        ss = wave_sum(ss);
+        if (lane == 0) ssq[row] = (u64_t)(ss * SSQ_FIX);
+#pragma unroll
+        for (int j = 0; j < 8; ++j) { u32x2 w; w.x = pk2(v[j][0], v[j][1]); w.y = pk2(v[j][2], v[j][3]); *((u32x2*)(outb + (size_t)row * DM) + lane + 64 * j) = w; }
     }
 }
 
@@ -452,12 +514,12 @@
     const size_t rowbase = (size_t)b * SEQ; const int q0 = ub * ROWS, NT = MODE ? (ub + 1) : (2 * ub + 2);
     const int qrow = q0 + rg * 32 + r;
     AT_WAITV(0);
-#define AT_ISSUE(t, buf) do { const bf16_t* gk_ = src + (rowbase + (size_t)(t) * 64) * pitch; \
+#define AT_ISSUE(t, buf) do { const bf16_t* gk_ = src + (rowbase + (size_t)(t) * 64) * pitch; int rv_ = r; asm volatile("" : "+v"(rv_)); \
         _Pragma("unroll") for (int i_ = 0; i_ < 4; ++i_) { const int c_ = wid * 4 + i_; const int row_ = c_ * 2 + hh; \
-            const bf16_t* pk_ = gk_ + (size_t)row_ * pitch + kcol + ((r ^ (row_ & 15)) << 3); \
-            __builtin_amdgcn_global_load_lds((const unsigned*)pk_, (LAS unsigned*)(lds + (buf) * 65536 + c_ * 1024), 16, 0, 0); \
-            const bf16_t* pv_ = gk_ + (size_t)row_ * pitch + vcol + ((r ^ ((row_ & 3) << 2)) << 3); \
-            __builtin_amdgcn_global_load_lds((const unsigned*)pv_, (LAS unsigned*)(lds + (buf) * 65536 + 32768 + c_ * 1024), 16, 0, 0); } } while (0)
+            const unsigned ok_ = (unsigned)(row_ * pitch + kcol + ((rv_ ^ (row_ & 15)) << 3)); \
+            __builtin_amdgcn_global_load_lds((const unsigned*)(gk_ + ok_), (LAS unsigned*)(lds + (buf) * 65536 + c_ * 1024), 16, 0, 0); \
+            const unsigned ov_ = (unsigned)(row_ * pitch + vcol + ((rv_ ^ ((row_ & 3) << 2)) << 3)); \
+            __builtin_amdgcn_global_load_lds((const unsigned*)(gk_ + ov_), (LAS unsigned*)(lds + (buf) * 65536 + 32768 + c_ * 1024), 16, 0, 0); } } while (0)
     AT_ISSUE(0, 0);
     bf16x8 qf[NKS];
     { const bf16_t* qp = src + (rowbase + qrow) * pitch + h * 256 + cc * 128 + 8 * hh;
@@ -480,7 +542,7 @@
         const bool active = MODE ? true : !(t == NT - 1 && rg < 2);
         if (active) {
             const LAS unsigned char* Kb = lds + (t & 1) * 65536; const LAS unsigned char* Vb = Kb + 32768;
-            int r15v = r15, q4v = q4 << 2; asm volatile("" : "+v"(r15v), "+v"(q4v));
+            int r15v = r15 ^ hh ^ kunit0, q4v = q4 << 2; asm volatile("" : "+v"(r15v), "+v"(q4v));
             bf16x8 pf[4];
             if constexpr (MODE) {
                 f32x16 p0, p1;
@@ -488,7 +550,7 @@
                 for (int i = 0; i < 16; ++i) { p0[i] = 0.f; p1[i] = 0.f; }
                 { const LAS unsigned char* kr0 = Kb + r * 512; const LAS unsigned char* kr1 = Kb + (32 + r) * 512;
 #pragma unroll
-                  for (int d0 = 0; d0 < NKS; ++d0) { const int uo = ((kunit0 + 2 * d0 + hh) ^ r15v) << 4;
+                  for (int d0 = 0; d0 < NKS; ++d0) { const int uo = ((2 * d0) ^ r15v) << 4;
                       const bf16x8 k0 = *(const LAS bf16x8*)(kr0 + uo); const bf16x8 k1 = *(const LAS bf16x8*)(kr1 + uo);
                       p0 = MF32(k0, qf[d0], p0); p1 = MF32(k1, qf[d0], p1);
                       if ((d0 & 3) == 3) __builtin_amdgcn_sched_barrier(0); } }
@@ -518,7 +580,7 @@
                     for (int i = 0; i < 16; ++i) p[i] = 0.f;
                     const LAS unsigned char* kr = Kb + (32 * blk + r) * 512;
 #pragma unroll
-                    for (int d0 = 0; d0 < NKS; ++d0) { const int uo = ((2 * d0 + hh) ^ r15v) << 4;
+                    for (int d0 = 0; d0 < NKS; ++d0) { const int uo = ((2 * d0) ^ r15v) << 4;
                         const bf16x8 k0 = *(const LAS bf16x8*)(kr + uo); p = MF32(k0, qf[d0], p);
                         if ((d0 & 3) == 3) __builtin_amdgcn_sched_barrier(0); }
                     const int kb = t * 64 + 32 * blk + 4 * hh;
@@ -623,7 +685,7 @@
 }
 
 struct Params { const float* in[26]; float* out; unsigned char* ws; int lo, hi; };
-constexpr int NPHASE = 22;
+constexpr int NPHASE = 17;
 
 __global__ void __launch_bounds__(512) fwd_megakernel(Params P) {
     extern __shared__ __attribute__((aligned(16))) unsigned char lds_raw[];
@@ -644,76 +706,81 @@
     cg::grid_group grid = cg::this_grid();
 #define SYNC(k) do { if (P.lo <= (k) && (k) + 1 < P.hi) grid.sync(); } while (0)
 #endif
+#ifndef DUPMASK
+#define DUPMASK 0u
+#endif
 #define IN(k) (P.lo <= (k) && (k) < P.hi)
-
-    if (IN(0)) {
+#define REP(k) for (int rep_ = 0; rep_ < (((DUPMASK >> (k)) & 1u) ? 2 : 1); ++rep_)
+
+    u64_t* SSQ = (u64_t*)(ws + WS_SSQ);
+    bf16_t* YC = (bf16_t*)(ws + WS_YC);
+    const float* rcos = (const float*)(ws + WS_RCOS); const float* rsin = (const float*)(ws + WS_RSIN);
+    const float* acos_ = (const float*)(ws + WS_ACOS); const float* asin_ = (const float*)(ws + WS_ASIN);
+    if (IN(0)) REP(0) {
         LAS float* scr = (LAS float*)(lds + wave * 16384);
         const size_t gsz = (size_t)DM * DFF;
 #pragma unroll 1
         for (int i = 0; i < 4; ++i) {
-            conv_matrix(P.in[2] + i * gsz, Wgu + (size_t)i * NGU * DM, DM, DFF, 1, scr, gw, NGW, lane);
-            conv_matrix(P.in[3] + i * gsz, Wgu + (size_t)i * NGU * DM, DM, DFF, 2, scr, gw, NGW, lane);
-            conv_matrix(P.in[4] + i * gsz, Wd + (size_t)i * DM * DFF, DFF, DM, 0, scr, gw, NGW, lane);
-        }
-        conv_matrix(P.in[6], Win, DM, PW, 0, scr, gw, NGW, lane);
-        conv_matrix(P.in[7], Wout, DM, DM, 0, scr, gw, NGW, lane);
-        conv_matrix(P.in[16], Wglu, 1024, 1024, 0, scr, gw, NGW, lane);
-        conv_matrix(P.in[18], Wqkv, DM, QW, 0, scr, gw, NGW, lane);
-        conv_matrix(P.in[19], Wco, DM, DM, 0, scr, gw, NGW, lane);
+            conv_matrix(P.in[2] + i * gsz, Wgu + (size_t)i * NGU * DM, DM, DFF, 1, ffn_norm + i * DM, scr, gw, NGW, lane);
+            conv_matrix(P.in[3] + i * gsz, Wgu + (size_t)i * NGU * DM, DM, DFF, 2, ffn_norm + i * DM, scr, gw, NGW, lane);
+            conv_matrix(P.in[4] + i * gsz, Wd + (size_t)i * DM * DFF, DFF, DM, 0, nullptr, scr, gw, NGW, lane);
+        }
+        conv_matrix(P.in[6], Win, DM, PW, 0, mix_norm, scr, gw, NGW, lane);
+        conv_matrix(P.in[7], Wout, DM, DM, 0, nullptr, scr, gw, NGW, lane);
+        conv_matrix(P.in[16], Wglu, 1024, 1024, 0, nullptr, scr, gw, NGW, lane);
+        conv_matrix(P.in[18], Wqkv, DM, QW, 0, mix_norm + DM, scr, gw, NGW, lane);
+        conv_matrix(P.in[19], Wco, DM, DM, 0, nullptr, scr, gw, NGW, lane);
         tables_phase(ws, nullptr, P.in[8], P.in[9], P.in[10], P.in[11], P.in[12], P.in[20], P.in[21], P.in[22], P.in[23], vcu * 512 + tid, G * 512);
-        rmsnorm_phase<true>(x, ffn_norm, XN, nullptr, gw, NGW, lane);
+        for (int i = vcu * 512 + tid; i < 5 * TT; i += G * 512) SSQ[TT + i] = 0ull;
+        cast_phase(x, XN, SSQ, gw, NGW, lane);
     }
     SYNC(0);
-    if (IN(1)) run_gemm(lds, XN, Wgu, TT, NGU, DM, EpiSwiglu{BIG, DFF});
+    if (IN(1)) { run_gemm(lds, XN, Wgu, TT, NGU, DM, EpiSwiglu{BIG, DFF, SSQ}); if ((DUPMASK >> 1) & 1u) { run_gemm(lds, XN, Wgu, TT, NGU, DM, EpiSwiglu{BIG, DFF, SSQ}); } }
     SYNC(1);
-    if (IN(2)) run_gemm(lds, BIG, Wd, TT, DM, DFF, EpiResid{x, out, DM, 0.5f});
+    if (IN(2)) run_gemm(lds, BIG, Wd, TT, DM, DFF, EpiResid<true, false, 1>{x, nullptr, XN, SSQ + 1 * TT});
+    if (IN(2) && ((DUPMASK >> 2) & 1u)) run_gemm(lds, BIG, Wd, TT, DM, DFF, EpiResid<false, false, 2>{nullptr, nullptr, XN, nullptr});
     SYNC(2);
-    if (IN(3)) rmsnorm_phase<true>(out, mix_norm, XN, nullptr, gw, NGW, lane);
+    if (IN(3)) { run_gemm(lds, XN, Win, TT, PW, DM, EpiWin{BIG, rcos, rsin, SSQ + 1 * TT}); if ((DUPMASK >> 3) & 1u) { run_gemm(lds, XN, Win, TT, PW, DM, EpiWin{BIG, rcos, rsin, SSQ + 1 * TT}); } }
     SYNC(3);
-    if (IN(4)) run_gemm(lds, XN, Win, TT, PW, DM, EpiWin{BIG, (const float*)(ws + WS_RCOS), (const float*)(ws + WS_RSIN)});
-    SYNC(4);
-    if (IN(5)) {
+    if (IN(4)) REP(4) {
 #ifndef NO_A0
-        attn_phase<0>(lds, BIG, PW, 1024, 2048, 4, XN, BIG, nullptr, 0.f, vcu, G);
+        attn_phase<0>(lds, BIG, PW, 1024, 2048, 4, YC, BIG, nullptr, 0.f, vcu, G);
 #endif
 #ifndef NO_S5
         s5_phase(lds, ws, BIG, P.in[13], P.in[14], P.in[15], ZB, vcu, G, wave, lane);
 #endif
     }
+    SYNC(4);
+    if (IN(5)) run_gemm(lds, ZB, Wglu, TT, 1024, 1024, EpiGlu{ZB, P.in[17], YC});
     SYNC(5);
-    if (IN(6)) run_gemm(lds, ZB, Wglu, TT, 1024, 1024, EpiGlu{ZB, P.in[17], XN});
+    if (IN(6)) run_gemm(lds, YC, Wout, TT, DM, DM, EpiResid<false, false, 0>{nullptr, nullptr, XN, SSQ + 2 * TT});
+    if (IN(6) && ((DUPMASK >> 6) & 1u)) run_gemm(lds, YC, Wout, TT, DM, DM, EpiResid<false, false, 2>{nullptr, nullptr, XN, nullptr});
     SYNC(6);
-    if (IN(7)) run_gemm(lds, XN, Wout, TT, DM, DM, EpiResid{out, out, DM, 1.0f});
+    if (IN(7)) { run_gemm(lds, XN, Wgu + (size_t)1 * NGU * DM, TT, NGU, DM, EpiSwiglu{BIG, DFF, SSQ + 2 * TT}); if ((DUPMASK >> 7) & 1u) { run_gemm(lds, XN, Wgu + (size_t)1 * NGU * DM, TT, NGU, DM, EpiSwiglu{BIG, DFF, SSQ + 2 * TT}); } }
     SYNC(7);
-    if (IN(8)) rmsnorm_phase<true>(out, ffn_norm + DM, XN, nullptr, gw, NGW, lane);
+    if (IN(8)) run_gemm(lds, BIG, Wd + (size_t)1 * DM * DFF, TT, DM, DFF, EpiResid<false, false, 1>{nullptr, nullptr, XN, SSQ + 3 * TT});
+    if (IN(8) && ((DUPMASK >> 8) & 1u)) run_gemm(lds, BIG, Wd + (size_t)1 * DM * DFF, TT, DM, DFF, EpiResid<false, false, 2>{nullptr, nullptr, XN, nullptr});
     SYNC(8);
-    if (IN(9)) run_gemm(lds, XN, Wgu + (size_t)1 * NGU * DM, TT, NGU, DM, EpiSwiglu{BIG, DFF});
+    if (IN(9)) { run_gemm(lds, XN, Wgu + (size_t)2 * NGU * DM, TT, NGU, DM, EpiSwiglu{BIG, DFF, SSQ + 3 * TT}); if ((DUPMASK >> 9) & 1u) { run_gemm(lds, XN, Wgu + (size_t)2 * NGU * DM, TT, NGU, DM, EpiSwiglu{BIG, DFF, SSQ + 3 * TT}); } }
     SYNC(9);
-    if (IN(10)) run_gemm(lds, BIG, Wd + (size_t)1 * DM * DFF, TT, DM, DFF, EpiResid{out, out, DM, 0.5f});
+    if (IN(10)) run_gemm(lds, BIG, Wd + (size_t)2 * DM * DFF, TT, DM, DFF, EpiResid<false, false, 1>{nullptr, nullptr, XN, SSQ + 4 * TT});
+    if (IN(10) && ((DUPMASK >> 10) & 1u)) run_gemm(lds, BIG, Wd + (size_t)2 * DM * DFF, TT, DM, DFF, EpiResid<false, false, 2>{nullptr, nullptr, XN, nullptr});
     SYNC(10);
-    if (IN(11)) rmsnorm_phase<true>(out, ffn_norm + 2 * DM, XN, nullptr, gw, NGW, lane);
+    if (IN(11)) { run_gemm(lds, XN, Wqkv, TT, QW, DM, EpiQkv{BIG, acos_, asin_, SSQ + 4 * TT}); if ((DUPMASK >> 11) & 1u) { run_gemm(lds, XN, Wqkv, TT, QW, DM, EpiQkv{BIG, acos_, asin_, SSQ + 4 * TT}); } }
     SYNC(11);
-    if (IN(12)) run_gemm(lds, XN, Wgu + (size_t)2 * NGU * DM, TT, NGU, DM, EpiSwiglu{BIG, DFF});
+#ifndef NO_A1
+    if (IN(12)) REP(12) { const float lam = ((const float*)(ws + WS_CTL))[0]; attn_phase<1>(lds, BIG, QW, 2048, 4096, 8, YC, nullptr, P.in[24], lam, vcu, G); }
+#endif
     SYNC(12);
-    if (IN(13)) run_gemm(lds, BIG, Wd + (size_t)2 * DM * DFF, TT, DM, DFF, EpiResid{out, out, DM, 0.5f});
+    if (IN(13)) run_gemm(lds, YC, Wco, TT, DM, DM, EpiResid<false, false, 0>{nullptr, nullptr, XN, SSQ + 5 * TT});
+    if (IN(13) && ((DUPMASK >> 13) & 1u)) run_gemm(lds, YC, Wco, TT, DM, DM, EpiResid<false, false, 2>{nullptr, nullptr, XN, nullptr});
     SYNC(13);
-    if (IN(14)) rmsnorm_phase<true>(out, mix_norm + DM, XN, nullptr, gw, NGW, lane);
+    if (IN(14)) { run_gemm(lds, XN, Wgu + (size_t)3 * NGU * DM, TT, NGU, DM, EpiSwiglu{BIG, DFF, SSQ + 5 * TT}); if ((DUPMASK >> 14) & 1u) { run_gemm(lds, XN, Wgu + (size_t)3 * NGU * DM, TT, NGU, DM, EpiSwiglu{BIG, DFF, SSQ + 5 * TT}); } }
     SYNC(14);
-    if (IN(15)) run_gemm(lds, XN, Wqkv, TT, QW, DM, EpiQkv{BIG, (const float*)(ws + WS_ACOS), (const float*)(ws + WS_ASIN)});
+    if (IN(15)) run_gemm(lds, BIG, Wd + (size_t)3 * DM * DFF, TT, DM, DFF, EpiResid<false, true, 1>{nullptr, out, XN, nullptr});
+    if (IN(15) && ((DUPMASK >> 15) & 1u)) run_gemm(lds, BIG, Wd + (size_t)3 * DM * DFF, TT, DM, DFF, EpiResid<false, false, 2>{nullptr, nullptr, XN, nullptr});
     SYNC(15);
-#ifndef NO_A1
-    if (IN(16)) { const float lam = ((const float*)(ws + WS_CTL))[0]; attn_phase<1>(lds, BIG, QW, 2048, 4096, 8, XN, nullptr, P.in[24], lam, vcu, G); }
-#endif
-    SYNC(16);
-    if (IN(17)) run_gemm(lds, XN, Wco, TT, DM, DM, EpiResid{out, out, DM, 1.0f});
-    SYNC(17);
-    if (IN(18)) rmsnorm_phase<true>(out, ffn_norm + 3 * DM, XN, nullptr, gw, NGW, lane);
-    SYNC(18);
-    if (IN(19)) run_gemm(lds, XN, Wgu + (size_t)3 * NGU * DM, TT, NGU, DM, EpiSwiglu{BIG, DFF});
-    SYNC(19);
-    if (IN(20)) run_gemm(lds, BIG, Wd + (size_t)3 * DM * DFF, TT, DM, DFF, EpiResid{out, out, DM, 0.5f});
-    SYNC(20);
-    if (IN(21)) rmsnorm_phase<false>(out, P.in[25], nullptr, out, gw, NGW, lane);
+    if (IN(16)) rmsnorm_phase<false>(out, P.in[25], nullptr, out, gw, NGW, lane);
 #undef IN
 #undef SYNC
 }
```

Result: no change. 11.29 ms (-1.8%).
